# Optimization experiments

Hardware: AMD Instinct MI355X
Metric: run time of the kernel (lower is better)

Reference implementation:

```python
"""Hybrid decoder trunk of DEPTH layers. Each layer computes
  x += 1/2 * SwiGLU(RMSNorm(x))                                   (macaron half-step FFN 1)
  x += W_out . concat[GLA | RG-LRU | RWKV-7 | Mamba-2 SSD](W_in . RMSNorm(x))  (parallel head groups)
  x += 1/2 * SwiGLU(RMSNorm(x))                                   (macaron half-step FFN 2)
followed by one final RMSNorm. Every token mixer is causal (position t reads positions <= t).
Input  x: (BATCH, SEQ, D_MODEL) float32.   Output: (BATCH, SEQ, D_MODEL).
"""
import math
import jax
import jax.numpy as jnp
from jax import lax
import numpy as np

D_MODEL = 1024
BATCH = 2
SEQ = 8192
DEPTH = 4

D_MIX = D_MODEL
W_GROUP = D_MIX // 4
D_FF = 2816
NORM_EPS = 1e-6
GROUP_NORM_EPS = 1e-5
CONV_W = 4

GLA_HEADS = 4
GLA_DK = W_GROUP // 2
GLA_DV = W_GROUP
GLA_HK = GLA_DK // GLA_HEADS
GLA_HV = GLA_DV // GLA_HEADS
GLA_RANK = 16
GLA_GATE_NORM = 16.0
GLA_CHUNK = 64
GLA_COLS = 2 * GLA_DK + 2 * GLA_DV + GLA_RANK

LRU_WIDTH = W_GROUP
LRU_BLOCKS = 4
LRU_BS = LRU_WIDTH // LRU_BLOCKS
LRU_C = 8.0
LRU_COLS = 2 * LRU_WIDTH

RW_WIDTH = W_GROUP
RW_HEADS = 4
RW_HS = RW_WIDTH // RW_HEADS
RW_W_RANK = 16
RW_A_RANK = 16
RW_V_RANK = 8
RW_G_RANK = 32
RW_DECAY_SCALE = math.exp(-0.5)
RW_GN_EPS = 64e-5
RW_COLS = 3 * RW_WIDTH + RW_W_RANK + RW_A_RANK + RW_G_RANK

SSD_DINNER = W_GROUP
SSD_HEADDIM = 64
SSD_HEADS = SSD_DINNER // SSD_HEADDIM
SSD_GROUPS = 2
SSD_DSTATE = 128
SSD_CHUNK = 128
SSD_CONV_DIM = SSD_DINNER + 2 * SSD_GROUPS * SSD_DSTATE
SSD_COLS = SSD_DINNER + SSD_CONV_DIM + SSD_HEADS

N_IN = GLA_COLS + LRU_COLS + RW_COLS + SSD_COLS


def split_cols(p, widths):
    offsets = [int(o) for o in np.cumsum(widths)[:-1]]
    return jnp.split(p, offsets, axis=-1)


def rmsnorm(x, w, eps=NORM_EPS):
    xf = x.astype(jnp.float32)
    y = xf * lax.rsqrt(jnp.mean(xf * xf, axis=-1, keepdims=True) + eps)
    return (y * w.astype(jnp.float32)).astype(x.dtype)


def swiglu(x, w_gate, w_up, w_down):
    return (jax.nn.silu(x @ w_gate) * (x @ w_up)) @ w_down


def causal_conv(x, w, b):
    """Depthwise causal conv y_t = sum_k w[k] * x_{t-K+1+k} + b.  x: (B,S,C), w: (K,C)."""
    k_w, ch = w.shape
    y = lax.conv_general_dilated(
        x, w[:, None, :].astype(x.dtype), window_strides=(1,), padding=[(k_w - 1, 0)],
        dimension_numbers=("NWC", "WIO", "NWC"), feature_group_count=ch)
    return y + b.astype(x.dtype)


def token_shift(x):
    return jnp.pad(x[:, :-1], ((0, 0), (1, 0), (0, 0)))


def gla_chunked(q, k, v, log_a):
    """Chunked causal GLA: S_t = diag(alpha_t) S_{t-1} + k_t^T v_t, o_t = q_t S_t.
    q, k, log_a: (B,S,H,DK); v: (B,S,H,DV). Returns (B,S,H,DV) float32."""
    bsz, seq, heads, dk = q.shape
    dv = v.shape[-1]
    n_chunks = seq // GLA_CHUNK

    def chunks(t):
        return t.astype(jnp.float32).reshape(bsz, n_chunks, GLA_CHUNK, heads, t.shape[-1])

    q, k, v, log_a = chunks(q), chunks(k), chunks(v), chunks(log_a)
    b = jnp.cumsum(log_a, axis=2)
    b_last = b[:, :, -1:]
    q_dec = q * jnp.exp(b)
    k_dec = k * jnp.exp(-b)
    causal = jnp.tril(jnp.ones((GLA_CHUNK, GLA_CHUNK), dtype=bool))
    scores = jnp.where(causal, jnp.einsum("bnihd,bnjhd->bnhij", q_dec, k_dec), 0.0)
    o_intra = jnp.einsum("bnhij,bnjhv->bnihv", scores, v)
    kv_chunk = jnp.einsum("bnjhd,bnjhv->nbhdv", k * jnp.exp(b_last - b), v)
    decay_chunk = jnp.exp(jnp.moveaxis(b_last[:, :, 0], 1, 0))

    def step(state, inp):
        dec, kv = inp
        return dec[..., None] * state + kv, state

    _, s_prev = lax.scan(step, jnp.zeros((bsz, heads, dk, dv), jnp.float32), (decay_chunk, kv_chunk))
    o_inter = jnp.einsum("bnihd,nbhdv->bnihv", q_dec, s_prev)
    return (o_intra + o_inter).reshape(bsz, seq, heads, dv)


def gla_group(p, alpha_up, alpha_bias, norm_w):
    bsz, seq, _ = p.shape
    q, k, v, g, stem = split_cols(p, (GLA_DK, GLA_DK, GLA_DV, GLA_DV, GLA_RANK))
    log_a = jax.nn.log_sigmoid((stem @ alpha_up + alpha_bias).astype(jnp.float32)) / GLA_GATE_NORM
    heads_k = lambda t: t.reshape(bsz, seq, GLA_HEADS, GLA_HK)
    o = gla_chunked(heads_k(q) * (GLA_HK ** -0.5), heads_k(k),
                    v.reshape(bsz, seq, GLA_HEADS, GLA_HV), heads_k(log_a))
    o = rmsnorm(o, norm_w, GROUP_NORM_EPS).reshape(bsz, seq, GLA_DV).astype(p.dtype)
    return o * jax.nn.silu(g)


def _linear_recurrence_combine(left, right):
    a_l, b_l = left
    a_r, b_r = right
    return a_l * a_r, a_r * b_l + b_r


def rglru_group(p, conv_w, conv_b, w_a, b_a, w_x, b_x, lam):
    bsz, seq, _ = p.shape
    xb, gate = split_cols(p, (LRU_WIDTH, LRU_WIDTH))
    xb = causal_conv(xb, conv_w, conv_b)
    xblk = xb.reshape(bsz, seq, LRU_BLOCKS, LRU_BS)
    r = jax.nn.sigmoid(jnp.einsum("bsnk,nkj->bsnj", xblk, w_a).reshape(bsz, seq, LRU_WIDTH) + b_a)
    i = jax.nn.sigmoid(jnp.einsum("bsnk,nkj->bsnj", xblk, w_x).reshape(bsz, seq, LRU_WIDTH) + b_x)
    log_a = -LRU_C * r.astype(jnp.float32) * jax.nn.softplus(-lam.astype(jnp.float32))
    a = jnp.exp(log_a)
    u = jnp.sqrt(-jnp.expm1(2.0 * log_a)) * (i * xb).astype(jnp.float32)
    _, h = lax.associative_scan(_linear_recurrence_combine, (a, u), axis=1)
    return h.astype(p.dtype) * jax.nn.gelu(gate)


def rwkv7_scan(r, w, k, v, a, b):
    """Generalised delta rule per head (state rows = value dim, cols = key dim):
    S_t = S_{t-1} (diag(w_t) + a_t^T b_t) + v_t^T k_t,   y_t = S_t r_t.   Inputs (B,S,H,N)."""
    bsz, _, heads, n = r.shape
    xs = tuple(jnp.moveaxis(t, 1, 0) for t in (r, w, k, v, a, b))

    def step(state, inp):
        r_t, w_t, k_t, v_t, a_t, b_t = inp
        sa = jnp.einsum("bhvk,bhk->bhv", state, a_t)
        state = (state * w_t[:, :, None, :] + sa[..., None] * b_t[:, :, None, :]
                 + v_t[..., None] * k_t[:, :, None, :])
        return state, jnp.einsum("bhvk,bhk->bhv", state, r_t)

    _, y = lax.scan(step, jnp.zeros((bsz, heads, n, n), jnp.float32), xs)
    return jnp.moveaxis(y, 0, 1)


def rwkv7_group(p, mu, w0, w2, a0, a2, g2, k_k, k_a, r_k, gn_w, gn_b, v_first, v_mix):
    bsz, seq, _ = p.shape
    p = p + (token_shift(p) - p) * mu
    r, k, v, s_w, s_a, s_g = split_cols(p, (RW_WIDTH, RW_WIDTH, RW_WIDTH, RW_W_RANK, RW_A_RANK, RW_G_RANK))
    log_w = -RW_DECAY_SCALE * jax.nn.sigmoid((w0 + jnp.tanh(s_w) @ w2).astype(jnp.float32))
    a = jax.nn.sigmoid(a0 + s_a @ a2)
    g = jax.nn.sigmoid(s_g) @ g2
    if v_mix is not None:
        v0, v1, v2 = v_mix
        v = v + (v_first - v) * jax.nn.sigmoid(v0 + (v @ v1) @ v2)
    heads = lambda t: t.astype(jnp.float32).reshape(bsz, seq, RW_HEADS, RW_HS)
    kk = heads(k * k_k)
    kk = kk / jnp.maximum(jnp.sqrt(jnp.sum(kk * kk, axis=-1, keepdims=True)), 1e-12)
    k = k * (1.0 + (a - 1.0) * k_a)
    rh, kh, vh, ah = heads(r), heads(k), heads(v), heads(a)
    y = rwkv7_scan(rh, heads(jnp.exp(log_w)), kh, vh, -kk, kk * ah)
    mean = jnp.mean(y, axis=-1, keepdims=True)
    var = jnp.mean(jnp.square(y - mean), axis=-1, keepdims=True)
    y = ((y - mean) * lax.rsqrt(var + RW_GN_EPS)).reshape(bsz, seq, RW_WIDTH) * gn_w + gn_b
    bonus = jnp.sum(rh * kh * r_k.astype(jnp.float32), axis=-1, keepdims=True) * vh
    y = (y + bonus.reshape(bsz, seq, RW_WIDTH)).astype(p.dtype) * g
    return y, v


def ssd_chunked(x, d_a, b_in, c_in):
    """Chunked SSD: h_t = exp(dA_t) h_{t-1} + B_t^T x_t, y_t = C_t h_t.
    x: (B,S,H,P) (already scaled by dt), d_a: (B,S,H), b_in/c_in: (B,S,G,N). Returns (B,S,H,P)."""
    bsz, seq, heads, hp = x.shape
    groups, n = b_in.shape[2], b_in.shape[3]
    rep = heads // groups
    nc = seq // SSD_CHUNK
    x = x.reshape(bsz, nc, SSD_CHUNK, groups, rep, hp)
    d_a = d_a.reshape(bsz, nc, SSD_CHUNK, groups, rep)
    b_in = b_in.astype(jnp.float32).reshape(bsz, nc, SSD_CHUNK, groups, n)
    c_in = c_in.astype(jnp.float32).reshape(bsz, nc, SSD_CHUNK, groups, n)
    cs = jnp.cumsum(d_a, axis=2)
    seg = cs[:, :, :, None] - cs[:, :, None, :]
    causal = jnp.tril(jnp.ones((SSD_CHUNK, SSD_CHUNK), dtype=bool))[:, :, None, None]
    decay = jnp.exp(jnp.where(causal, seg, -jnp.inf))
    cb = jnp.einsum("bclgn,bcsgn->bclsg", c_in, b_in)
    y_diag = jnp.einsum("bclsgr,bcsgrp->bclgrp", cb[..., None] * decay, x)
    cs_last = cs[:, :, -1]
    x_to_end = x * jnp.exp(cs_last[:, :, None] - cs)[..., None]
    states = jnp.einsum("bcsgn,bcsgrp->cbgrpn", b_in, x_to_end)

    def step(h, inp):
        dec, st = inp
        return dec[..., None, None] * h + st, h

    _, h_prev = lax.scan(step, jnp.zeros((bsz, groups, rep, hp, n), jnp.float32),
                         (jnp.moveaxis(jnp.exp(cs_last), 1, 0), states))
    y_off = jnp.einsum("bclgn,cbgrpn->bclgrp", c_in, h_prev) * jnp.exp(cs)[..., None]
    return (y_diag + y_off).reshape(bsz, seq, heads, hp)


def mamba2_group(p, conv_w, conv_b, dt_bias, a_log, d_skip, norm_w):
    bsz, seq, _ = p.shape
    z, xbc, dt = split_cols(p, (SSD_DINNER, SSD_CONV_DIM, SSD_HEADS))
    xbc = jax.nn.silu(causal_conv(xbc, conv_w, conv_b))
    xs, b_in, c_in = split_cols(xbc, (SSD_DINNER, SSD_GROUPS * SSD_DSTATE, SSD_GROUPS * SSD_DSTATE))
    dt = jax.nn.softplus(dt.astype(jnp.float32) + dt_bias.astype(jnp.float32))
    a = -jnp.exp(a_log.astype(jnp.float32))
    xh = xs.astype(jnp.float32).reshape(bsz, seq, SSD_HEADS, SSD_HEADDIM)
    grp = lambda t: t.reshape(bsz, seq, SSD_GROUPS, SSD_DSTATE)
    y = ssd_chunked(xh * dt[..., None], dt * a, grp(b_in), grp(c_in))
    y = y + d_skip.astype(jnp.float32)[:, None] * xh
    y = y.reshape(bsz, seq, SSD_DINNER) * jax.nn.silu(z.astype(jnp.float32))
    gsz = SSD_DINNER // SSD_GROUPS
    y = rmsnorm(y.reshape(bsz, seq, SSD_GROUPS, gsz), norm_w.reshape(SSD_GROUPS, gsz), GROUP_NORM_EPS)
    return y.reshape(bsz, seq, SSD_DINNER).astype(p.dtype)


def setup_inputs(seed: int = 0) -> dict:
    key = jax.random.key(seed)
    keys = jax.random.split(key, 64)
    counter = [0]

    def nk():
        k = keys[counter[0]]
        counter[0] += 1
        return k

    def nrm(shape, scale):
        return jax.random.normal(nk(), shape, jnp.float32) * scale

    def gain(shape):
        return 1.0 + nrm(shape, 0.02)

    def unif(shape, lo, hi):
        return jax.random.uniform(nk(), shape, jnp.float32, lo, hi)

    L = DEPTH
    lru_s = unif((L, LRU_WIDTH), 0.9, 0.999) ** (1.0 / LRU_C)
    dt0 = jnp.exp(unif((L, SSD_HEADS), math.log(1e-3), math.log(1e-1)))
    return {
        "x": nrm((BATCH, SEQ, D_MODEL), 1.0),
        "ffn1_norm": gain((L, D_MODEL)),
        "ffn1_w_gate": nrm((L, D_MODEL, D_FF), D_MODEL ** -0.5),
        "ffn1_w_up": nrm((L, D_MODEL, D_FF), D_MODEL ** -0.5),
        "ffn1_w_down": nrm((L, D_FF, D_MODEL), D_FF ** -0.5),
        "mix_norm": gain((L, D_MODEL)),
        "w_in": nrm((L, D_MODEL, N_IN), D_MODEL ** -0.5),
        "w_out": nrm((L, D_MIX, D_MODEL), D_MIX ** -0.5),
        "gla_alpha_up": nrm((L, GLA_RANK, GLA_DK), GLA_RANK ** -0.5),
        "gla_alpha_bias": nrm((L, GLA_DK), 0.1),
        "gla_norm": gain((L, GLA_HV)),
        "lru_conv_w": nrm((L, CONV_W, LRU_WIDTH), CONV_W ** -0.5),
        "lru_conv_b": nrm((L, LRU_WIDTH), 0.02),
        "lru_w_a": nrm((L, LRU_BLOCKS, LRU_BS, LRU_BS), LRU_BS ** -0.5),
        "lru_b_a": nrm((L, LRU_WIDTH), 0.02),
        "lru_w_x": nrm((L, LRU_BLOCKS, LRU_BS, LRU_BS), LRU_BS ** -0.5),
        "lru_b_x": nrm((L, LRU_WIDTH), 0.02),
        "lru_lambda": jnp.log(lru_s) - jnp.log1p(-lru_s),
        "rw_mu": unif((L, RW_COLS), 0.0, 1.0),
        "rw_w0": nrm((L, RW_WIDTH), 1.0),
        "rw_w2": nrm((L, RW_W_RANK, RW_WIDTH), RW_W_RANK ** -0.5),
        "rw_a0": nrm((L, RW_WIDTH), 0.1),
        "rw_a2": nrm((L, RW_A_RANK, RW_WIDTH), RW_A_RANK ** -0.5),
        "rw_g2": nrm((L, RW_G_RANK, RW_WIDTH), RW_G_RANK ** -0.5),
        "rw_v0": nrm((L - 1, RW_WIDTH), 0.1),
        "rw_v1": nrm((L - 1, RW_WIDTH, RW_V_RANK), RW_WIDTH ** -0.5),
        "rw_v2": nrm((L - 1, RW_V_RANK, RW_WIDTH), RW_V_RANK ** -0.5),
        "rw_k_k": 0.85 + nrm((L, RW_WIDTH), 0.02),
        "rw_k_a": gain((L, RW_WIDTH)),
        "rw_r_k": nrm((L, RW_HEADS, RW_HS), 0.1),
        "rw_gn_w": gain((L, RW_WIDTH)),
        "rw_gn_b": nrm((L, RW_WIDTH), 0.02),
        "ssd_conv_w": nrm((L, CONV_W, SSD_CONV_DIM), CONV_W ** -0.5),
        "ssd_conv_b": nrm((L, SSD_CONV_DIM), 0.02),
        "ssd_dt_bias": dt0 + jnp.log(-jnp.expm1(-dt0)),
        "ssd_a_log": jnp.log(unif((L, SSD_HEADS), 1.0, 16.0)),
        "ssd_d": gain((L, SSD_HEADS)),
        "ssd_norm": gain((L, SSD_DINNER)),
        "ffn2_norm": gain((L, D_MODEL)),
        "ffn2_w_gate": nrm((L, D_MODEL, D_FF), D_MODEL ** -0.5),
        "ffn2_w_up": nrm((L, D_MODEL, D_FF), D_MODEL ** -0.5),
        "ffn2_w_down": nrm((L, D_FF, D_MODEL), D_FF ** -0.5),
        "final_norm": gain((D_MODEL,)),
    }


def reference(x, ffn1_norm, ffn1_w_gate, ffn1_w_up, ffn1_w_down, mix_norm, w_in, w_out,
              gla_alpha_up, gla_alpha_bias, gla_norm,
              lru_conv_w, lru_conv_b, lru_w_a, lru_b_a, lru_w_x, lru_b_x, lru_lambda,
              rw_mu, rw_w0, rw_w2, rw_a0, rw_a2, rw_g2, rw_v0, rw_v1, rw_v2,
              rw_k_k, rw_k_a, rw_r_k, rw_gn_w, rw_gn_b,
              ssd_conv_w, ssd_conv_b, ssd_dt_bias, ssd_a_log, ssd_d, ssd_norm,
              ffn2_norm, ffn2_w_gate, ffn2_w_up, ffn2_w_down, final_norm):
    v_first = None
    for l in range(DEPTH):
        x = x + 0.5 * swiglu(rmsnorm(x, ffn1_norm[l]), ffn1_w_gate[l], ffn1_w_up[l], ffn1_w_down[l])
        proj = rmsnorm(x, mix_norm[l]) @ w_in[l]
        p_gla, p_lru, p_rw, p_ssd = split_cols(proj, (GLA_COLS, LRU_COLS, RW_COLS, SSD_COLS))
        y_gla = gla_group(p_gla, gla_alpha_up[l], gla_alpha_bias[l], gla_norm[l])
        y_lru = rglru_group(p_lru, lru_conv_w[l], lru_conv_b[l], lru_w_a[l], lru_b_a[l],
                            lru_w_x[l], lru_b_x[l], lru_lambda[l])
        v_mix = None if l == 0 else (rw_v0[l - 1], rw_v1[l - 1], rw_v2[l - 1])
        y_rw, v_rw = rwkv7_group(p_rw, rw_mu[l], rw_w0[l], rw_w2[l], rw_a0[l], rw_a2[l], rw_g2[l],
                                 rw_k_k[l], rw_k_a[l], rw_r_k[l], rw_gn_w[l], rw_gn_b[l], v_first, v_mix)
        if l == 0:
            v_first = v_rw
        y_ssd = mamba2_group(p_ssd, ssd_conv_w[l], ssd_conv_b[l], ssd_dt_bias[l], ssd_a_log[l],
                             ssd_d[l], ssd_norm[l])
        y = jnp.concatenate([y_gla, y_lru, y_rw, y_ssd], axis=-1)
        x = x + y @ w_out[l]
        x = x + 0.5 * swiglu(rmsnorm(x, ffn2_norm[l]), ffn2_w_gate[l], ffn2_w_up[l], ffn2_w_down[l])
    return rmsnorm(x, final_norm)
```

## Files before the change

kernel.hip:

```cpp
#include <hip/hip_runtime.h>
#include <hip/hip_cooperative_groups.h>
#include <cstdio>
#include <cstdint>
namespace cg = cooperative_groups;
namespace pg8 {
#define PG8_LAS __attribute__((address_space(3)))
typedef unsigned short bf16_t;
typedef short bf16x8 __attribute__((ext_vector_type(8)));
typedef float f32x4 __attribute__((ext_vector_type(4)));
typedef unsigned u32x4 __attribute__((ext_vector_type(4)));
constexpr int BM = 256, BK = 64, HALF = 128, HTB = HALF * BK * 2  , STAGE_BYTES = 8 * HTB, NXCD = 8, WGM = 8;

__host__ __device__ __forceinline__ int lds_byte(int r, int c) { const int st = (r >> 4) * 2 + (c >> 5), rr = r & 15, cc = c & 31, ob = rr * 64 + cc * 2; return st * 1024 + (ob ^ (((ob >> 9) & 1) << 5)); }
__host__ __device__ __forceinline__ void stage_rc(int b, int& R, int& C) { const int st = b / 1024, sb = b % 1024, swz = sb ^ (((sb >> 9) & 1) << 5); R = (st >> 1) * 16 + swz / 64; C = (st & 1) * 32 + (swz % 64) / 2; }
__host__ __device__ __forceinline__ int perm32(int rho) { const int n = rho >> 4, i = rho & 15; return 8 * (i >> 2) + 4 * n + (i & 3); }

struct Unit { int pm, pn; };
struct Gemm { const bf16_t* A; const bf16_t* Bt; int M, N, K; };

struct StaticOrder {
    int nM, nN, nwg, G, c;
    __host__ __device__ void init(int M, int N, int G_, int c_) { nM = M / BM; nN = N / BM; nwg = nM * nN; G = G_; c = c_; }
    __host__ __device__ bool next(int i, Unit& u) const {
        const long L = (long)i * G + c; if (L >= nwg) return false;
        int wgid = (int)L; { const int q = nwg / NXCD, r = nwg % NXCD, xcd = wgid % NXCD, off = wgid / NXCD; wgid = (xcd < r ? xcd * (q + 1) : r * (q + 1) + (xcd - r) * q) + off; }
        const int nig = WGM * nN, gid = wgid / nig, fm = gid * WGM, gsz = (nM - fm) < WGM ? (nM - fm) : WGM;
        u.pm = fm + ((wgid % nig) % gsz); u.pn = (wgid % nig) / gsz; return true;
    }
    __device__ __forceinline__ void a_ready(const Unit&) const {}
    __device__ __forceinline__ void done(const Unit&) const {}
};

__device__ __forceinline__ unsigned cvt_pk_bf16(float lo, float hi) { unsigned r; asm volatile("v_cvt_pk_bf16_f32 %0, %1, %2" : "=v"(r) : "v"(lo), "v"(hi)); return r; }
typedef float f32x2 __attribute__((ext_vector_type(2)));
template <class Epi, class Sched, bool ALIGN_EPI = false, bool SP2 = false>
__device__ __forceinline__ void gemm_phase(PG8_LAS unsigned char* lds, const Gemm g, const Sched& S, const Epi& E) {
    int tid_ = threadIdx.x; asm volatile("" : "+v"(tid_));
    const int tid = tid_, wid = __builtin_amdgcn_readfirstlane(tid >> 6), lane = tid & 63, wr = wid >> 2, wc = wid & 3, fr = lane & 15, fq = lane >> 4;
    const int K = g.K, nt = K / BK;
    unsigned voffA[2], voffB[2];
#pragma unroll
    for (int i = 0; i < 2; ++i) { int R, C; stage_rc(tid * 16 + i * 8192, R, C); const int Rb = Epi::PERM ? ((R & ~31) + perm32(R & 31)) : R;
        voffA[i] = (unsigned)(R * K + C) * 2u; voffB[i] = (unsigned)(Rb * K + C) * 2u; }
    const size_t kstep = (size_t)(BK * 2);
    const size_t hstep = (size_t)HALF * K * 2;
    const size_t tstep = 2 * hstep;
    const unsigned ldsw = (unsigned)wid * 1024u;
    const int aoff = lds_byte(wr * 64 + fr, fq * 8), boff = lds_byte(wc * 32 + fr, fq * 8);
#define PG8_SA(b, h) (((b) * 2 + (h)) * HTB)
#define PG8_SB(b, h) ((4 + (b) * 2 + (h)) * HTB)
#define PG8_STAGE(bufoff, gbase, voff) do { _Pragma("unroll") for (int _i = 0; _i < 2; ++_i) \
        __builtin_amdgcn_global_load_lds((const unsigned*)((const char*)(gbase) + (voff)[_i]), (PG8_LAS unsigned*)(lds + (bufoff) + ldsw + _i * 8192), 16, 0, 0); } while (0)
#define PG8_LDA(dst, b, h) do { _Pragma("unroll") for (int m = 0; m < 4; ++m) _Pragma("unroll") for (int k = 0; k < 2; ++k) dst[m][k] = *(const PG8_LAS bf16x8*)(lds + PG8_SA(b, h) + aoff + m * 2048 + k * 1024); } while (0)
#define PG8_LDB(dst, b, h) do { _Pragma("unroll") for (int n = 0; n < 2; ++n) _Pragma("unroll") for (int k = 0; k < 2; ++k) dst[n][k] = *(const PG8_LAS bf16x8*)(lds + PG8_SB(b, h) + boff + n * 2048 + k * 1024); } while (0)
#define PG8_MMA(ai, bj, At, Bt) do { __builtin_amdgcn_s_setprio(1); _Pragma("unroll") for (int m = 0; m < 4; ++m) _Pragma("unroll") for (int n = 0; n < 2; ++n) _Pragma("unroll") for (int k = 0; k < 2; ++k) \
        acc[ai][bj][m][n] = __builtin_amdgcn_mfma_f32_16x16x32_bf16(Bt[n][k], At[m][k], acc[ai][bj][m][n], 0, 0, 0); __builtin_amdgcn_s_setprio(0); } while (0)
#define PG8_WAIT_V(n) asm volatile("s_waitcnt vmcnt(" #n ")" ::: "memory")
#define PG8_WAIT_L(n) asm volatile("s_waitcnt lgkmcnt(" #n ")" ::: "memory")
#define PG8_BAR __builtin_amdgcn_s_barrier()
#define PG8_SCHED __builtin_amdgcn_sched_barrier(0)
    Unit cur, nxt; int ui = 0;
    if (!S.next(0, cur)) return;
    f32x4 acc[2][2][4][2];
#pragma unroll
    for (int a = 0; a < 2; ++a)
#pragma unroll
        for (int b = 0; b < 2; ++b)
#pragma unroll
            for (int m = 0; m < 4; ++m)
#pragma unroll
                for (int n = 0; n < 2; ++n) acc[a][b][m][n] = (f32x4){0.f, 0.f, 0.f, 0.f};
    bf16x8 At[4][2], B0[2][2], B1[2][2];
    const char* cA = (const char*)g.A + (size_t)cur.pm * tstep; const char* cB = (const char*)g.Bt + (size_t)cur.pn * tstep;
    S.a_ready(cur);
    if constexpr (SP2) {
        PG8_STAGE(PG8_SB(0, 0), cB, voffB); PG8_STAGE(PG8_SB(0, 1), cB + hstep, voffB); PG8_STAGE(PG8_SA(0, 0), cA, voffA); PG8_STAGE(PG8_SA(0, 1), cA + hstep, voffA);
        if (wr == 1) PG8_BAR;
        PG8_WAIT_V(2); PG8_BAR;
        PG8_STAGE(PG8_SB(1, 0), cB + kstep, voffB); PG8_STAGE(PG8_SA(1, 0), cA + kstep, voffA); PG8_STAGE(PG8_SB(1, 1), cB + hstep + kstep, voffB);
        PG8_WAIT_V(6); PG8_BAR;
    } else {
        PG8_STAGE(PG8_SB(0, 0), cB, voffB); PG8_STAGE(PG8_SA(0, 0), cA, voffA); PG8_STAGE(PG8_SB(0, 1), cB + hstep, voffB); PG8_STAGE(PG8_SA(0, 1), cA + hstep, voffA);
        if (wr == 1) PG8_BAR;
        PG8_WAIT_V(4); PG8_BAR;
        PG8_STAGE(PG8_SB(1, 0), cB + kstep, voffB); PG8_STAGE(PG8_SA(1, 0), cA + kstep, voffA); PG8_STAGE(PG8_SB(1, 1), cB + hstep + kstep, voffB);
        PG8_WAIT_V(6); PG8_BAR;
    }
    for (;;) {
        const bool has_next = S.next(ui + 1, nxt);
        const char* nA = has_next ? (const char*)g.A + (size_t)nxt.pm * tstep : cA; const char* nB = has_next ? (const char*)g.Bt + (size_t)nxt.pn * tstep : cB;
        for (int t = 0; t < nt; t += 2) {
            const bool last = (t == nt - 2);
            const char* a1 = cA + (size_t)(t + 1) * kstep;
            const char* a2 = last ? nA : cA + (size_t)(t + 2) * kstep; const char* b2 = last ? nB : cB + (size_t)(t + 2) * kstep;
            const char* a3 = a2 + kstep; const char* b3 = b2 + kstep;
            if (last && has_next) S.a_ready(nxt);
            if constexpr (SP2) {
            PG8_LDB(B0, 0, 0); PG8_LDB(B1, 0, 1); PG8_SCHED; PG8_LDA(At, 0, 0); PG8_STAGE(PG8_SA(1, 1), a1 + hstep, voffA);
            PG8_WAIT_V(8); PG8_WAIT_L(0); PG8_BAR; PG8_MMA(0, 0, At, B0); PG8_MMA(0, 1, At, B1); PG8_BAR; PG8_SCHED;
            PG8_LDA(At, 0, 1); PG8_STAGE(PG8_SB(0, 0), b2, voffB); PG8_STAGE(PG8_SB(0, 1), b2 + hstep, voffB); PG8_STAGE(PG8_SA(0, 0), a2, voffA);
            PG8_WAIT_V(8); PG8_WAIT_L(0); PG8_BAR; PG8_MMA(1, 0, At, B0); PG8_MMA(1, 1, At, B1); PG8_BAR; PG8_SCHED;
            PG8_LDB(B0, 1, 0); PG8_LDB(B1, 1, 1); PG8_SCHED; PG8_LDA(At, 1, 0); PG8_STAGE(PG8_SA(0, 1), a2 + hstep, voffA);
            PG8_WAIT_V(8); PG8_WAIT_L(0); PG8_BAR; PG8_MMA(0, 0, At, B0); PG8_MMA(0, 1, At, B1); PG8_BAR; PG8_SCHED;
            PG8_LDA(At, 1, 1); PG8_STAGE(PG8_SB(1, 0), b3, voffB); PG8_STAGE(PG8_SB(1, 1), b3 + hstep, voffB); PG8_STAGE(PG8_SA(1, 0), a3, voffA);
            PG8_WAIT_V(8); PG8_WAIT_L(0); PG8_BAR; PG8_MMA(1, 0, At, B0); PG8_MMA(1, 1, At, B1); PG8_BAR; PG8_SCHED;
            } else {
            PG8_LDB(B0, 0, 0); PG8_SCHED; PG8_LDA(At, 0, 0); PG8_STAGE(PG8_SA(1, 1), a1 + hstep, voffA);
            PG8_WAIT_L(8); PG8_BAR; PG8_WAIT_L(0); PG8_MMA(0, 0, At, B0); PG8_BAR; PG8_SCHED;
            PG8_LDB(B1, 0, 1); PG8_STAGE(PG8_SB(0, 0), b2, voffB);
            PG8_BAR; PG8_WAIT_L(0); PG8_MMA(0, 1, At, B1); PG8_BAR;
            PG8_LDA(At, 0, 1); PG8_STAGE(PG8_SA(0, 0), a2, voffA);
            PG8_BAR; PG8_WAIT_L(0); PG8_MMA(1, 0, At, B0); PG8_BAR; PG8_SCHED;
            PG8_STAGE(PG8_SB(0, 1), b2 + hstep, voffB);
            PG8_WAIT_V(6); PG8_BAR; PG8_MMA(1, 1, At, B1); PG8_BAR;
            PG8_LDB(B0, 1, 0); PG8_SCHED; PG8_LDA(At, 1, 0); PG8_STAGE(PG8_SA(0, 1), a2 + hstep, voffA);
            PG8_WAIT_L(8); PG8_BAR; PG8_WAIT_L(0); PG8_MMA(0, 0, At, B0); PG8_BAR; PG8_SCHED;
            PG8_LDB(B1, 1, 1); PG8_STAGE(PG8_SB(1, 0), b3, voffB);
            PG8_BAR; PG8_WAIT_L(0); PG8_MMA(0, 1, At, B1); PG8_BAR;
            PG8_LDA(At, 1, 1); PG8_STAGE(PG8_SA(1, 0), a3, voffA);
            PG8_BAR; PG8_WAIT_L(0); PG8_MMA(1, 0, At, B0); PG8_BAR; PG8_SCHED;
            PG8_STAGE(PG8_SB(1, 1), b3 + hstep, voffB);
            PG8_WAIT_V(6); PG8_BAR; PG8_MMA(1, 1, At, B1); PG8_BAR;
            }
        }
        if constexpr (ALIGN_EPI) { if (wr == 0) PG8_BAR; }
        if constexpr (!Epi::AFTER_DRAIN) { E(acc, cur, wr, wc, fr, fq); S.done(cur); }
        if (!has_next) break;
#pragma unroll
        for (int a = 0; a < 2; ++a)
#pragma unroll
            for (int b = 0; b < 2; ++b)
#pragma unroll
                for (int m = 0; m < 4; ++m)
#pragma unroll
                    for (int n = 0; n < 2; ++n) acc[a][b][m][n] = (f32x4){0.f, 0.f, 0.f, 0.f};
        cur = nxt; cA = nA; cB = nB; ++ui;
        if constexpr (ALIGN_EPI) { if (wr == 1) PG8_BAR; }
    }
    PG8_WAIT_V(0);
    if constexpr (!ALIGN_EPI) { if (wr == 0) PG8_BAR; }
    PG8_BAR;
    if constexpr (Epi::AFTER_DRAIN) { E.fused(acc, cur, wr, wc, fr, fq, lds, wid, lane); S.done(cur); }
#undef PG8_SA
#undef PG8_SB
#undef PG8_STAGE
#undef PG8_LDA
#undef PG8_LDB
#undef PG8_MMA
#undef PG8_WAIT_V
#undef PG8_WAIT_L
#undef PG8_BAR
#undef PG8_SCHED
}
}
#define LAS __attribute__((address_space(3)))
typedef unsigned short bf16;
typedef float f4 __attribute__((ext_vector_type(4)));
typedef float f2 __attribute__((ext_vector_type(2)));
#define LO2(v) __builtin_shufflevector(v, v, 0, 1)
#define HI2(v) __builtin_shufflevector(v, v, 2, 3)
typedef unsigned u2 __attribute__((ext_vector_type(2)));
typedef unsigned u4 __attribute__((ext_vector_type(4)));
using pg8::f32x4;

constexpr int M = 16384, D = 1024, FF = 2816, NIN = 3156, NINP = 3328, NL = 4, SEQ = 8192;
constexpr int LDS_BYTES = 147456;
constexpr size_t HM = 524288;
constexpr size_t WS_WGU1 = 0, WS_WD1 = 22 * HM, WS_WIN = 33 * HM, WS_WOUT = 46 * HM, WS_WGU2 = 50 * HM, WS_WD2 = 72 * HM;
constexpr size_t MiB = 1048576;
constexpr size_t WS_XB = 42 * MiB;
constexpr size_t WS_OGLA = WS_XB, WS_YRW = WS_XB + 8 * MiB, WS_YSSD = WS_XB + 16 * MiB;
constexpr size_t WS_Y = 74 * MiB;
constexpr size_t WS_PROJ = 106 * MiB;
constexpr size_t WS_VFIRST = 210 * MiB;
constexpr size_t WS_SS = 226 * MiB;
constexpr size_t WS_RWR = 227 * MiB, WS_RWK = 235 * MiB, WS_RWV = 243 * MiB, WS_RWKK = 251 * MiB, WS_RWB = 259 * MiB;
constexpr size_t WS_RWW = 267 * MiB;
constexpr size_t WS_RWG = 283 * MiB;
constexpr size_t WS_RWBON = 291 * MiB;
constexpr size_t WS_XBC = 292 * MiB;
constexpr size_t WS_DT = 316 * MiB, WS_DEC = 317 * MiB;
constexpr size_t WS_LRA = 318 * MiB, WS_LRH = 334 * MiB;
constexpr size_t WS_SEGA = 350 * MiB, WS_SEGH = 351 * MiB, WS_CARRY = 352 * MiB;
constexpr int NCH = 32, CHL = SEQ / NCH;
constexpr size_t WS_RWP = 353 * MiB, WS_RWU = 357 * MiB;
constexpr size_t WS_GLU = 361 * MiB, WS_GLD = 363 * MiB;
constexpr size_t WS_SSU = 364 * MiB, WS_SSD = 372 * MiB;
constexpr size_t WS_CTL = 373 * MiB;
constexpr size_t WS_END = 374 * MiB;

constexpr int PC_GQ = 0, PC_GK = 128, PC_GV = 256, PC_GG = 512, PC_GSTEM = 768, PC_LX = 784, PC_LG = 1040, PC_RW = 1296, PC_SZ = 2128, PC_SXBC = 2384, PC_SDT = 3152;

__device__ __forceinline__ float bf2f(bf16 v) { return __uint_as_float((unsigned)v << 16); }
__device__ __forceinline__ float bflo(unsigned w) { return __uint_as_float(w << 16); }
__device__ __forceinline__ float bfhi(unsigned w) { return __uint_as_float(w & 0xffff0000u); }
__device__ __forceinline__ unsigned pk2(float lo, float hi) { return pg8::cvt_pk_bf16(lo, hi); }
__device__ __forceinline__ float sigmoidf_(float x) { return 1.f / (1.f + __expf(-x)); }
__device__ __forceinline__ float siluf_(float x) { return x / (1.f + __expf(-x)); }
__device__ __forceinline__ float tanhf_(float x) { return 1.f - 2.f / (1.f + __expf(2.f * x)); }
__device__ __forceinline__ float softplusf_(float x) { return fmaxf(x, 0.f) + log1pf(__expf(-fabsf(x))); }
__device__ __forceinline__ float gelu_tanh(float x) { const float u = 0.7978845608028654f * (x + 0.044715f * x * x * x); return 0.5f * x * (1.f + tanhf_(u)); }
__device__ __forceinline__ float wave_sum(float v) {
#pragma unroll
    for (int o = 1; o < 64; o <<= 1) v += __shfl_xor(v, o);
    return v;
}
__device__ __forceinline__ float dpp_mov(float x, const int ctrl_sel) {
    const int v = __builtin_bit_cast(int, x); int r;
    if (ctrl_sel == 0) r = __builtin_amdgcn_update_dpp(0, v, 0xB1, 0xF, 0xF, true);
    else if (ctrl_sel == 1) r = __builtin_amdgcn_update_dpp(0, v, 0x4E, 0xF, 0xF, true);
    else r = __builtin_amdgcn_update_dpp(0, v, 0x141, 0xF, 0xF, true);
    return __builtin_bit_cast(float, r);
}
__device__ __forceinline__ float red8(float x) { x += dpp_mov(x, 0); x += dpp_mov(x, 1); x += dpp_mov(x, 2); return x; }
__device__ __forceinline__ float rstd_row(const float* ss, int row) { const f4 p = *(const f4*)(ss + (size_t)row * 4); return rsqrtf(((p.x + p.y) + (p.z + p.w)) * (1.f / 1024.f) + 1e-6f); }

struct EpiGU {
    static constexpr bool PERM = true, AFTER_DRAIN = true;
    bf16* H; const float* ss;
    __device__ __forceinline__ void fused(f32x4 (&acc)[2][2][4][2], const pg8::Unit& u, int wr, int wc, int fr, int fq, LAS unsigned char* lds, int wid, int lane) const {
#pragma unroll
        for (int ai = 0; ai < 2; ++ai)
#pragma unroll
            for (int m = 0; m < 4; ++m) {
                const int row = u.pm * 256 + ai * 128 + wr * 64 + m * 16 + fr; const float rs = rstd_row(ss, row);
                float hv[8];
#pragma unroll
                for (int n = 0; n < 2; ++n)
#pragma unroll
                    for (int e = 0; e < 4; ++e) { const float g = acc[ai][0][m][n][e] * rs, up = acc[ai][1][m][n][e] * rs; hv[n * 4 + e] = siluf_(g) * up; }
                u4 w; w.x = pk2(hv[0], hv[1]); w.y = pk2(hv[2], hv[3]); w.z = pk2(hv[4], hv[5]); w.w = pk2(hv[6], hv[7]);
                *(u4*)(H + (size_t)row * FF + u.pn * 128 + wc * 32 + 8 * fq) = w;
                asm volatile("" ::: "memory");
            }
    }
};
struct EpiProj {
    static constexpr bool PERM = true, AFTER_DRAIN = true;
    bf16* O; const float* ss;
    __device__ __forceinline__ void fused(f32x4 (&acc)[2][2][4][2], const pg8::Unit& u, int wr, int wc, int fr, int fq, LAS unsigned char* lds, int wid, int lane) const {
#pragma unroll
        for (int ai = 0; ai < 2; ++ai)
#pragma unroll
            for (int m = 0; m < 4; ++m) {
                const int row = u.pm * 256 + ai * 128 + wr * 64 + m * 16 + fr; const float rs = rstd_row(ss, row);
#pragma unroll
                for (int bj = 0; bj < 2; ++bj) { const f32x4 v0 = acc[ai][bj][m][0] * rs, v1 = acc[ai][bj][m][1] * rs;
                    u4 w; w.x = pk2(v0[0], v0[1]); w.y = pk2(v0[2], v0[3]); w.z = pk2(v1[0], v1[1]); w.w = pk2(v1[2], v1[3]);
                    *(u4*)(O + (size_t)row * NINP + u.pn * 256 + bj * 128 + wc * 32 + 8 * fq) = w; }
                asm volatile("" ::: "memory");
            }
    }
};
struct EpiResid {
    static constexpr bool PERM = true, AFTER_DRAIN = true;
    const float* xin; float* xout; bf16* xb; float* ss; float scale;
    __device__ __forceinline__ void fused(f32x4 (&acc)[2][2][4][2], const pg8::Unit& u, int wr, int wc, int fr, int fq, LAS unsigned char* lds, int wid, int lane) const {
        LAS float* P = (LAS float*)lds;
#pragma unroll
        for (int ai = 0; ai < 2; ++ai)
#pragma unroll
            for (int m = 0; m < 4; ++m) {
                const int rt = ai * 128 + wr * 64 + m * 16 + fr; const size_t row = (size_t)u.pm * 256 + rt; float sq = 0.f;
#pragma unroll
                for (int bj = 0; bj < 2; ++bj) { const size_t off = row * D + u.pn * 256 + bj * 128 + wc * 32 + 8 * fq;
                    f32x4 x0 = *(const f32x4*)(xin + off), x1 = *(const f32x4*)(xin + off + 4);
                    x0 += acc[ai][bj][m][0] * scale; x1 += acc[ai][bj][m][1] * scale;
                    *(f32x4*)(xout + off) = x0; *(f32x4*)(xout + off + 4) = x1;
                    u4 w; w.x = pk2(x0[0], x0[1]); w.y = pk2(x0[2], x0[3]); w.z = pk2(x1[0], x1[1]); w.w = pk2(x1[2], x1[3]);
                    *(u4*)(xb + off) = w;
                    sq += (x0[0] * x0[0] + x0[1] * x0[1]) + (x0[2] * x0[2] + x0[3] * x0[3]) + (x1[0] * x1[0] + x1[1] * x1[1]) + (x1[2] * x1[2] + x1[3] * x1[3]); }
                sq += __shfl_xor(sq, 16); sq += __shfl_xor(sq, 32);
                if (fq == 0) P[rt * 4 + wc] = sq;
            }
        __syncthreads();
        const int tid = wid * 64 + lane;
        if (tid < 256) ss[(size_t)(u.pm * 256 + tid) * 4 + u.pn] = (P[tid * 4 + 0] + P[tid * 4 + 1]) + (P[tid * 4 + 2] + P[tid * 4 + 3]);
        __syncthreads();
    }
};
struct OneUnit { pg8::StaticOrder b; int r;
    __device__ __forceinline__ bool next(int i, pg8::Unit& u) const { return i == 0 && b.next(r, u); }
    __device__ __forceinline__ void a_ready(const pg8::Unit&) const {}
    __device__ __forceinline__ void done(const pg8::Unit&) const {} };

__device__ __forceinline__ void tr_item(const float* W, int ldn, int nvalid, int col0, const float* sc, bf16* WT, int K, int row0, int k0, LAS float* scr, int lane) {
    const int c = col0 + (lane & 31);
#pragma unroll 8
    for (int i = 0; i < 32; ++i) { const int kk = 2 * i + (lane >> 5); float v = (c < nvalid) ? W[(size_t)(k0 + kk) * ldn + c] : 0.f; if (sc) v *= sc[k0 + kk]; scr[kk * 33 + (lane & 31)] = v; }
    asm volatile("s_waitcnt lgkmcnt(0)" ::: "memory");
    const int c8 = lane & 7;
#pragma unroll
    for (int j = 0; j < 4; ++j) { const int n = (lane >> 3) + 8 * j; const LAS float* s = scr + (8 * c8) * 33 + n;
        u4 o; o.x = pk2(s[0 * 33], s[1 * 33]); o.y = pk2(s[2 * 33], s[3 * 33]); o.z = pk2(s[4 * 33], s[5 * 33]); o.w = pk2(s[6 * 33], s[7 * 33]);
        *(u4*)(WT + (size_t)(row0 + n) * K + k0 + 8 * c8) = o; }
    asm volatile("s_waitcnt lgkmcnt(0)" ::: "memory");
}
__device__ __forceinline__ void tr_gu(const float* Wg, const float* Wu, const float* nw, bf16* WT, int it, LAS float* scr, int lane) {
    const int kb = it / 176, nb = it % 176, row0 = nb * 32, pn = row0 >> 8, half = (row0 >> 7) & 1, i0 = row0 & 127;
    tr_item(half ? Wu : Wg, FF, FF, pn * 128 + i0, nw, WT, D, row0, kb * 64, scr, lane);
}
__device__ __forceinline__ void phase_convert(const float* const* in, unsigned char* ws, int l, LAS unsigned char* lds, int gw, int NGW, int wave, int lane) {
    LAS float* scr = (LAS float*)(lds + wave * 16384);
    const size_t oFF = (size_t)l * D * FF;
    constexpr int I_GU = 2816, I_D = 1408, I_IN = 1664, I_OUT = 512, NIT = 2 * I_GU + 2 * I_D + I_IN + I_OUT;
    for (int it = gw; it < NIT; it += NGW) {
        int r = it;
        if (r < I_GU) { tr_gu(in[2] + oFF, in[3] + oFF, in[1] + l * D, (bf16*)(ws + WS_WGU1), r, scr, lane); continue; } r -= I_GU;
        if (r < I_D) { tr_item(in[4] + oFF, D, D, (r % 32) * 32, nullptr, (bf16*)(ws + WS_WD1), FF, (r % 32) * 32, (r / 32) * 64, scr, lane); continue; } r -= I_D;
        if (r < I_IN) { tr_item(in[6] + (size_t)l * D * NIN, NIN, NIN, (r % 104) * 32, in[5] + l * D, (bf16*)(ws + WS_WIN), D, (r % 104) * 32, (r / 104) * 64, scr, lane); continue; } r -= I_IN;
        if (r < I_OUT) { tr_item(in[7] + (size_t)l * D * D, D, D, (r % 32) * 32, nullptr, (bf16*)(ws + WS_WOUT), D, (r % 32) * 32, (r / 32) * 64, scr, lane); continue; } r -= I_OUT;
        if (r < I_GU) { tr_gu(in[39] + oFF, in[40] + oFF, in[38] + l * D, (bf16*)(ws + WS_WGU2), r, scr, lane); continue; } r -= I_GU;
        tr_item(in[41] + oFF, D, D, (r % 32) * 32, nullptr, (bf16*)(ws + WS_WD2), FF, (r % 32) * 32, (r / 32) * 64, scr, lane);
    }
}
__device__ __forceinline__ void phase_init_rows(const float* x, bf16* xb, float* ss, int gw, int NGW, int lane) {
    for (int m = gw; m < M; m += NGW) {
        const f4* xr = (const f4*)(x + (size_t)m * D) + lane; float s = 0.f; u2* o = (u2*)(xb + (size_t)m * D) + lane;
#pragma unroll
        for (int j = 0; j < 4; ++j) { const f4 v = xr[64 * j]; s += (v.x * v.x + v.y * v.y) + (v.z * v.z + v.w * v.w); u2 w; w.x = pk2(v.x, v.y); w.y = pk2(v.z, v.w); o[64 * j] = w; }
        s = wave_sum(s);
        if (lane < 4) ss[(size_t)m * 4 + lane] = lane == 0 ? s : 0.f;
    }
}
__device__ __forceinline__ void phase_final(float* x, const float* fw, int gw, int NGW, int lane) {
    for (int m = gw; m < M; m += NGW) {
        f4* xr = (f4*)(x + (size_t)m * D) + lane; f4 v[4]; float s = 0.f;
#pragma unroll
        for (int j = 0; j < 4; ++j) { v[j] = xr[64 * j]; s += (v[j].x * v[j].x + v[j].y * v[j].y) + (v[j].z * v[j].z + v[j].w * v[j].w); }
        const float rs = rsqrtf(wave_sum(s) * (1.f / 1024.f) + 1e-6f);
#pragma unroll
        for (int j = 0; j < 4; ++j) { const f4 w = ((const f4*)fw)[lane + 64 * j]; xr[64 * j] = v[j] * rs * w; }
    }
}
#define XB_TMO      128
#define XB_XCNT(j)  (256  + 64 * (j))
#define XB_XSUB(j)  (1280 + 64 * (j))
#define XB_XGEN(j)  (2304 + 64 * (j))
#define XB_TOP      3328
#define XB_TOPGEN   3392
#define XCD_BAR_WORDS 3456
#define XB_SPIN_CAP (1u << 18)

__device__ __forceinline__ unsigned xb_ld(unsigned* p)              { return __hip_atomic_load(p, __ATOMIC_RELAXED, __HIP_MEMORY_SCOPE_AGENT); }
__device__ __forceinline__ unsigned xb_add(unsigned* p, unsigned v) { return __hip_atomic_fetch_add(p, v, __ATOMIC_RELAXED, __HIP_MEMORY_SCOPE_AGENT); }
__device__ __forceinline__ unsigned xb_xcc_id() { return (unsigned)__builtin_amdgcn_s_getreg((3 << 11) | 20) & 0xFu; }
#define XB_SPIN(cond, bar) do { unsigned _sp = 0; while (cond) { __builtin_amdgcn_s_sleep(1); \
    if ((++_sp & 255u) == 0u) { if (xb_ld(&(bar)[XB_TMO])) break; if (_sp > XB_SPIN_CAP) { atomicAdd(&(bar)[XB_TMO], 1u); break; } } } } while (0)

struct XcdBarrier {
    unsigned* bar; unsigned x;
    volatile LAS unsigned* st;
};

__device__ __forceinline__ XcdBarrier xcd_barrier_post(unsigned* bar, volatile LAS unsigned* st) {
    XcdBarrier b; b.bar = bar; b.x = xb_xcc_id(); b.st = st;
    if (threadIdx.x == 0) (void)xb_add(&bar[XB_XCNT(b.x)], 1u);
    return b;
}
__device__ __forceinline__ void xcd_barrier_complete(unsigned* bar, unsigned x, unsigned& nloc, unsigned& nx) {
    const unsigned G = gridDim.x * gridDim.y * gridDim.z;
    unsigned sum, cnt, mine, sp = 0u;
    for (;;) {
        sum = 0u; cnt = 0u; mine = 0u;
#pragma unroll
        for (unsigned j = 0; j < 16; ++j) { const unsigned c = xb_ld(&bar[XB_XCNT(j)]); sum += c; cnt += (c > 0u) ? 1u : 0u; mine = (j == x) ? c : mine; }
        if (sum == G) break;
        __builtin_amdgcn_s_sleep(1);
        if ((++sp & 255u) == 0u) { if (xb_ld(&bar[XB_TMO])) break; if (sp > XB_SPIN_CAP) { atomicAdd(&bar[XB_TMO], 1u); break; } }
    }
    nloc = mine > 0u ? mine : 1u; nx = cnt > 0u ? cnt : 1u;
}

__device__ __forceinline__ void xcd_barrier(const XcdBarrier& b) {
    asm volatile("s_waitcnt vmcnt(0)" ::: "memory");
    __syncthreads();
    if (threadIdx.x == 0) {
        unsigned* bar = b.bar;
        __builtin_amdgcn_s_waitcnt(0);
        unsigned nloc = b.st[0], nx = b.st[1];
        if (nloc == 0u) { xcd_barrier_complete(bar, b.x, nloc, nx); b.st[0] = nloc; b.st[1] = nx; }
        const unsigned old = xb_add(&bar[XB_XSUB(b.x)], 1u);
        const unsigned gen = old / nloc;
        if (old + 1u == (gen + 1u) * nloc) {
            __builtin_amdgcn_fence(__ATOMIC_RELEASE, "agent");
            asm volatile("s_waitcnt vmcnt(0)" ::: "memory");
            const unsigned og = xb_add(&bar[XB_TOP], 1u);
            const unsigned tg = og / nx;
            if (og + 1u == (tg + 1u) * nx) xb_add(&bar[XB_TOPGEN], 1u);
            else XB_SPIN(xb_ld(&bar[XB_TOPGEN]) == tg, bar);
            __builtin_amdgcn_fence(__ATOMIC_ACQUIRE, "agent");
            xb_add(&bar[XB_XGEN(b.x)], 1u);
            asm volatile("s_waitcnt vmcnt(0)" ::: "memory");
        } else {
            XB_SPIN(xb_ld(&bar[XB_XGEN(b.x)]) == gen, bar);
            __builtin_amdgcn_fence(__ATOMIC_ACQUIRE, "agent");
            asm volatile("s_waitcnt vmcnt(0)" ::: "memory");
        }
    }
    __syncthreads();
}
__device__ __forceinline__ void prep_lru(const float* const* in, unsigned char* ws, int l, int item, LAS unsigned char* lds, int tid) {
    const bf16* PROJ = (const bf16*)(ws + WS_PROJ); LAS float* X = (LAS float*)lds; LAS float* G = X + 32 * 256;
    const int t0 = item * 32; const float* cw = in[11] + l * 4 * 256; const float* cb = in[12] + l * 256;
#pragma unroll
    for (int it = 0; it < 2; ++it) { const int idx = tid + it * 512, t = idx >> 5, cv = idx & 31, tok = t0 + t, pos = tok & (SEQ - 1);
        f4 a0 = *(const f4*)(cb + cv * 8), a1 = *(const f4*)(cb + cv * 8 + 4);
#pragma unroll
        for (int k = 0; k < 4; ++k) { u4 x = (u4){0u, 0u, 0u, 0u}; if (pos - 3 + k >= 0) x = *(const u4*)(PROJ + (size_t)(tok - 3 + k) * NINP + PC_LX + cv * 8);
            const f4 w0 = *(const f4*)(cw + k * 256 + cv * 8), w1 = *(const f4*)(cw + k * 256 + cv * 8 + 4);
            a0 += w0 * (f4){bflo(x.x), bfhi(x.x), bflo(x.y), bfhi(x.y)}; a1 += w1 * (f4){bflo(x.z), bfhi(x.z), bflo(x.w), bfhi(x.w)}; }
        *(LAS f4*)(X + t * 256 + cv * 8) = a0; *(LAS f4*)(X + t * 256 + cv * 8 + 4) = a1; }
    __syncthreads();
    const int gsel = tid >> 8, c = tid & 255, blk = c >> 6, j = c & 63;
    { const float* pw = (gsel ? in[15] : in[13]) + (size_t)l * 16384 + blk * 4096 + j; const float bias = (gsel ? in[16] : in[14])[l * 256 + c];
#pragma unroll 1
      for (int kh = 0; kh < 2; ++kh) { float wv[32];
#pragma unroll
          for (int k = 0; k < 32; ++k) wv[k] = pw[(kh * 32 + k) * 64];
#pragma unroll 1
          for (int t = 0; t < 32; ++t) { const LAS f4* xr = (const LAS f4*)(X + t * 256 + blk * 64 + kh * 32); float d0 = 0.f, d1 = 0.f;
#pragma unroll
              for (int k4 = 0; k4 < 8; k4 += 2) { const f4 v = xr[k4], w = xr[k4 + 1];
                  d0 += v.x * wv[4 * k4] + v.y * wv[4 * k4 + 1] + v.z * wv[4 * k4 + 2] + v.w * wv[4 * k4 + 3];
                  d1 += w.x * wv[4 * k4 + 4] + w.y * wv[4 * k4 + 5] + w.z * wv[4 * k4 + 6] + w.w * wv[4 * k4 + 7]; }
              LAS float* gp = G + (gsel * 32 + t) * 256 + c;
              if (kh == 0) *gp = d0 + d1; else *gp = sigmoidf_(*gp + d0 + d1 + bias); } } }
    __syncthreads();
    { const float sp = softplusf_(-in[17][l * 256 + c]);
#pragma unroll 4
      for (int tt = 0; tt < 16; ++tt) { const int t = gsel * 16 + tt; const float r = G[t * 256 + c], ig = G[(32 + t) * 256 + c], la = -8.f * r * sp, av = __expf(la), u = sqrtf(fmaxf(1.f - av * av, 0.f)) * (ig * X[t * 256 + c]);
          G[t * 256 + c] = av; G[(32 + t) * 256 + c] = u; } }
    __syncthreads();
    if (tid < 256) { float h = 0.f, A = 1.f; float* LRA = (float*)(ws + WS_LRA); float* LRH = (float*)(ws + WS_LRH);
#pragma unroll 4
        for (int t = 0; t < 32; ++t) { const float av = G[t * 256 + c], u = G[(32 + t) * 256 + c];
            h = av * h + u; A *= av; const size_t o = (size_t)(t0 + t) * 256 + c; LRA[o] = A; LRH[o] = h; }
        ((float*)(ws + WS_SEGA))[item * 256 + c] = A; ((float*)(ws + WS_SEGH))[item * 256 + c] = h; }
    __syncthreads();
}
__device__ __forceinline__ void prep_ssd(const float* const* in, unsigned char* ws, int l, int item, int tid) {
    const bf16* PROJ = (const bf16*)(ws + WS_PROJ);
    const int t0 = item * 32; const float* cw = in[32] + l * 4 * 768; const float* cb = in[33] + l * 768;
#pragma unroll 2
    for (int it = 0; it < 6; ++it) { const int idx = tid + it * 512, t = idx / 96, cv = idx - t * 96, tok = t0 + t, pos = tok & (SEQ - 1);
        f4 a0 = *(const f4*)(cb + cv * 8), a1 = *(const f4*)(cb + cv * 8 + 4);
#pragma unroll
        for (int k = 0; k < 4; ++k) { u4 x = (u4){0u, 0u, 0u, 0u}; if (pos - 3 + k >= 0) x = *(const u4*)(PROJ + (size_t)(tok - 3 + k) * NINP + PC_SXBC + cv * 8);
            const f4 w0 = *(const f4*)(cw + k * 768 + cv * 8), w1 = *(const f4*)(cw + k * 768 + cv * 8 + 4);
            a0 += w0 * (f4){bflo(x.x), bfhi(x.x), bflo(x.y), bfhi(x.y)}; a1 += w1 * (f4){bflo(x.z), bfhi(x.z), bflo(x.w), bfhi(x.w)}; }
        u4 o; o.x = pk2(siluf_(a0.x), siluf_(a0.y)); o.y = pk2(siluf_(a0.z), siluf_(a0.w)); o.z = pk2(siluf_(a1.x), siluf_(a1.y)); o.w = pk2(siluf_(a1.z), siluf_(a1.w));
        *(u4*)((bf16*)(ws + WS_XBC) + (size_t)tok * 768 + cv * 8) = o; }
    if (tid < 128) { const int t = tid >> 2, hh = tid & 3, tok = t0 + t; const float dt = softplusf_(bf2f(PROJ[(size_t)tok * NINP + PC_SDT + hh]) + in[34][l * 4 + hh]);
        ((float*)(ws + WS_DT))[tok * 4 + hh] = dt; ((float*)(ws + WS_DEC))[tok * 4 + hh] = __expf(-dt * __expf(in[35][l * 4 + hh])); }
}
__device__ __forceinline__ void prep_rw(const float* const* in, unsigned char* ws, int l, int item, LAS unsigned char* lds, int tid) {
    const bf16* PROJ = (const bf16*)(ws + WS_PROJ); LAS float* P = (LAS float*)lds; LAS float* VV = (LAS float*)(lds + 32 * 832 * 4);
    const int t0 = item * 32; const float* mu = in[18] + l * 832;
    LAS float* V1 = VV + 256;
#pragma unroll
    for (int it = 0; it < 7; ++it) { const int idx = tid + it * 512; if (idx < 3328) { const int t = idx / 104, cv = idx - t * 104, tok = t0 + t;
        const bf16* pc = PROJ + (size_t)tok * NINP + PC_RW + cv * 8; const u4 cur = *(const u4*)pc; u4 prv = (u4){0u, 0u, 0u, 0u}; if (tok & (SEQ - 1)) prv = *(const u4*)(pc - NINP);
        const f4 m0 = *(const f4*)(mu + cv * 8), m1 = *(const f4*)(mu + cv * 8 + 4);
        const f4 c0 = (f4){bflo(cur.x), bfhi(cur.x), bflo(cur.y), bfhi(cur.y)}, c1 = (f4){bflo(cur.z), bfhi(cur.z), bflo(cur.w), bfhi(cur.w)};
        const f4 p0 = (f4){bflo(prv.x), bfhi(prv.x), bflo(prv.y), bfhi(prv.y)}, p1 = (f4){bflo(prv.z), bfhi(prv.z), bflo(prv.w), bfhi(prv.w)};
        f4 v0 = c0 + (p0 - c0) * m0, v1 = c1 + (p1 - c1) * m1;
        if (cv == 96 || cv == 97) { v0 = (f4){tanhf_(v0.x), tanhf_(v0.y), tanhf_(v0.z), tanhf_(v0.w)}; v1 = (f4){tanhf_(v1.x), tanhf_(v1.y), tanhf_(v1.z), tanhf_(v1.w)}; }
        else if (cv >= 100) { v0 = (f4){sigmoidf_(v0.x), sigmoidf_(v0.y), sigmoidf_(v0.z), sigmoidf_(v0.w)}; v1 = (f4){sigmoidf_(v1.x), sigmoidf_(v1.y), sigmoidf_(v1.z), sigmoidf_(v1.w)}; }
        *(LAS f4*)(P + t * 832 + cv * 8) = v0; *(LAS f4*)(P + t * 832 + cv * 8 + 4) = v1; } }
    if (l > 0) *(LAS f4*)(V1 + tid * 4) = *(const f4*)(in[25] + (size_t)(l - 1) * 2048 + tid * 4);
    __syncthreads();
    if (l > 0 && tid < 256) { const int t = tid >> 3, j = tid & 7; float s = 0.f;
#pragma unroll 4
        for (int c4 = 0; c4 < 64; ++c4) { const f4 pv = *(const LAS f4*)(P + t * 832 + 512 + 4 * c4); s += pv.x * V1[(4 * c4) * 8 + j] + pv.y * V1[(4 * c4 + 1) * 8 + j] + pv.z * V1[(4 * c4 + 2) * 8 + j] + pv.w * V1[(4 * c4 + 3) * 8 + j]; }
        VV[t * 8 + j] = s; }
    __syncthreads();
    const int half = tid >> 8, c = tid & 255, hh = c >> 6, lane = tid & 63;
    float zw[16], za[16], gg[16], zv[16];
    { const float w0 = in[19][l * 256 + c], a0 = in[21][l * 256 + c], v0 = l > 0 ? in[24][(l - 1) * 256 + c] : 0.f;
#pragma unroll
      for (int tt = 0; tt < 16; ++tt) { zw[tt] = w0; za[tt] = a0; gg[tt] = 0.f; zv[tt] = v0; } }
    const LAS float* ph = P + half * 16 * 832;
    { const float* w2p = in[20] + (size_t)l * 4096 + c; const float* a2p = in[22] + (size_t)l * 4096 + c;
#pragma unroll 1
      for (int j4 = 0; j4 < 4; ++j4) { const float wa = w2p[(4 * j4) * 256], wb = w2p[(4 * j4 + 1) * 256], wc_ = w2p[(4 * j4 + 2) * 256], wd_ = w2p[(4 * j4 + 3) * 256];
          const float aa = a2p[(4 * j4) * 256], ab = a2p[(4 * j4 + 1) * 256], ac = a2p[(4 * j4 + 2) * 256], ad = a2p[(4 * j4 + 3) * 256];
#pragma unroll
          for (int tt = 0; tt < 16; ++tt) { const f4 sw = *(const LAS f4*)(ph + tt * 832 + 768 + 4 * j4), sa = *(const LAS f4*)(ph + tt * 832 + 784 + 4 * j4);
              zw[tt] += sw.x * wa + sw.y * wb + sw.z * wc_ + sw.w * wd_; za[tt] += sa.x * aa + sa.y * ab + sa.z * ac + sa.w * ad; } } }
    { const float* g2p = in[23] + (size_t)l * 8192 + c;
#pragma unroll 1
      for (int j4 = 0; j4 < 8; ++j4) { const float ga = g2p[(4 * j4) * 256], gb = g2p[(4 * j4 + 1) * 256], gc = g2p[(4 * j4 + 2) * 256], gd = g2p[(4 * j4 + 3) * 256];
#pragma unroll
          for (int tt = 0; tt < 16; ++tt) { const f4 sg = *(const LAS f4*)(ph + tt * 832 + 800 + 4 * j4); gg[tt] += sg.x * ga + sg.y * gb + sg.z * gc + sg.w * gd; } } }
    if (l > 0) { const float* v2p = in[26] + (size_t)(l - 1) * 2048 + c;
#pragma unroll 1
      for (int j4 = 0; j4 < 2; ++j4) { const float va = v2p[(4 * j4) * 256], vb = v2p[(4 * j4 + 1) * 256], vc = v2p[(4 * j4 + 2) * 256], vd = v2p[(4 * j4 + 3) * 256];
#pragma unroll
          for (int tt = 0; tt < 16; ++tt) { const f4 sv = *(const LAS f4*)(VV + (half * 16 + tt) * 8 + 4 * j4); zv[tt] += sv.x * va + sv.y * vb + sv.z * vc + sv.w * vd; } } }
    const float kkw = in[27][l * 256 + c], kaw = in[28][l * 256 + c], rkw = in[29][l * 256 + c];
    float* VF = (float*)(ws + WS_VFIRST);
#pragma unroll
    for (int tt = 0; tt < 16; ++tt) { const int t = half * 16 + tt; const size_t o = (size_t)(t0 + t) * 256 + c; const LAS float* pr = P + t * 832;
        const float r = pr[c], k = pr[256 + c]; float v = pr[512 + c];
        const float wd = __expf(-0.6065306597126334f * sigmoidf_(zw[tt])), av = sigmoidf_(za[tt]), g = gg[tt];
        if (l > 0) v = v + (VF[o] - v) * sigmoidf_(zv[tt]); else VF[o] = v;
        float kk = k * kkw; const float nrm = sqrtf(wave_sum(kk * kk)); kk = kk / fmaxf(nrm, 1e-12f);
        const float k2 = k * (1.f + (av - 1.f) * kaw);
        const float bon = wave_sum(r * k2 * rkw);
        ((bf16*)(ws + WS_RWR))[o] = (bf16)pk2(r, 0.f); ((bf16*)(ws + WS_RWK))[o] = (bf16)pk2(k2, 0.f); ((bf16*)(ws + WS_RWV))[o] = (bf16)pk2(v, 0.f);
        ((bf16*)(ws + WS_RWKK))[o] = (bf16)pk2(kk, 0.f); ((bf16*)(ws + WS_RWB))[o] = (bf16)pk2(kk * av, 0.f); ((bf16*)(ws + WS_RWG))[o] = (bf16)pk2(g, 0.f);
        ((float*)(ws + WS_RWW))[o] = wd;
        if (lane == 0) ((float*)(ws + WS_RWBON))[(t0 + t) * 4 + hh] = bon;
        asm volatile("" ::: "memory"); }
    __syncthreads();
}
__device__ __forceinline__ void phase_prep(const float* const* in, unsigned char* ws, int l, LAS unsigned char* lds, int tid) {
    constexpr int N_L = 512, N_R = 512, N_S = 512;
    for (int it = blockIdx.x; it < N_L + N_R + N_S; it += gridDim.x) {
        if (it < N_L) {
#ifndef SKIP_PL
            prep_lru(in, ws, l, it, lds, tid);
#endif
        } else if (it < N_L + N_R) {
#ifndef SKIP_PR
            prep_rw(in, ws, l, it - N_L, lds, tid);
#endif
        } else {
#ifndef SKIP_PS
            prep_ssd(in, ws, l, it - N_L - N_R, tid);
#endif
        }
    }
}

template <int MODE> __device__ __forceinline__ void scan_rw(unsigned char* ws, int item, LAS unsigned char* lds, int tid) {
    LAS float* LW = (LAS float*)lds; LAS float* LKK = LW + 2048; LAS float* LB = LW + 4096; LAS float* LK = LW + 6144; LAS float* LR = LW + 8192; LAS float* LV = LW + 10240; LAS float* LY = LW + 12288;
    const int bh = item / NCH, ch = item % NCH, hh = bh & 3, tokb = (bh >> 2) * SEQ + ch * CHL, nsub = CHL / 32;
    const int st = tid >> 4, sc4 = (tid & 15) * 4, row = tid >> 3, sl = tid & 7;
    const bf16* gR = (const bf16*)(ws + WS_RWR); const bf16* gK = (const bf16*)(ws + WS_RWK); const bf16* gV = (const bf16*)(ws + WS_RWV); const bf16* gKK = (const bf16*)(ws + WS_RWKK); const bf16* gB = (const bf16*)(ws + WS_RWB);
    const float* gW = (const float*)(ws + WS_RWW); bf16* gY = (bf16*)(ws + WS_YRW);
    float* gU = (float*)(ws + WS_RWU) + (size_t)item * 4096 + row * 64 + sl * 8; float* gP = (float*)(ws + WS_RWP) + (size_t)item * 4096 + row * 64 + sl * 8;
    f2 s[4], p[4];
    if (MODE == 1) { const f4 a = *(const f4*)gU, c = *(const f4*)(gU + 4); s[0] = LO2(a); s[1] = HI2(a); s[2] = LO2(c); s[3] = HI2(c); }
    else {
#pragma unroll
        for (int i = 0; i < 4; ++i) { s[i] = (f2){0.f, 0.f}; p[i] = (f2){(sl * 8 + 2 * i == row) ? 1.f : 0.f, (sl * 8 + 2 * i + 1 == row) ? 1.f : 0.f}; } }
    u2 pr, pk, pv, pkk, pb; f4 pw;
    { const size_t o = (size_t)(tokb + st) * 256 + hh * 64 + sc4; if (MODE == 1) pr = *(const u2*)(gR + o); pk = *(const u2*)(gK + o); pv = *(const u2*)(gV + o); pkk = *(const u2*)(gKK + o); pb = *(const u2*)(gB + o); pw = *(const f4*)(gW + o); }
    for (int sub = 0; sub < nsub; ++sub) {
        const int so = st * 64 + sc4;
        *(LAS f4*)(LW + so) = pw; if (MODE == 1) *(LAS f4*)(LR + so) = (f4){bflo(pr.x), bfhi(pr.x), bflo(pr.y), bfhi(pr.y)}; *(LAS f4*)(LK + so) = (f4){bflo(pk.x), bfhi(pk.x), bflo(pk.y), bfhi(pk.y)};
        *(LAS f4*)(LV + so) = (f4){bflo(pv.x), bfhi(pv.x), bflo(pv.y), bfhi(pv.y)}; *(LAS f4*)(LKK + so) = (f4){bflo(pkk.x), bfhi(pkk.x), bflo(pkk.y), bfhi(pkk.y)}; *(LAS f4*)(LB + so) = (f4){bflo(pb.x), bfhi(pb.x), bflo(pb.y), bfhi(pb.y)};
        __syncthreads();
        if (sub + 1 < nsub) { const size_t o = (size_t)(tokb + (sub + 1) * 32 + st) * 256 + hh * 64 + sc4; if (MODE == 1) pr = *(const u2*)(gR + o); pk = *(const u2*)(gK + o); pv = *(const u2*)(gV + o); pkk = *(const u2*)(gKK + o); pb = *(const u2*)(gB + o); pw = *(const f4*)(gW + o); }
        {
            const int ob = sl * 8; f4 w0, w1, a0, a1, b0, b1, k0, k1, r0 = (f4){0.f, 0.f, 0.f, 0.f}, r1 = r0; float vv;
#define RW_LOAD(T) { const int o_ = ((T) & 31) * 64 + ob; w0 = *(const LAS f4*)(LW + o_); w1 = *(const LAS f4*)(LW + o_ + 4); a0 = *(const LAS f4*)(LKK + o_); a1 = *(const LAS f4*)(LKK + o_ + 4); b0 = *(const LAS f4*)(LB + o_); b1 = *(const LAS f4*)(LB + o_ + 4); \
            k0 = *(const LAS f4*)(LK + o_); k1 = *(const LAS f4*)(LK + o_ + 4); if (MODE == 1) { r0 = *(const LAS f4*)(LR + o_); r1 = *(const LAS f4*)(LR + o_ + 4); } vv = LV[((T) & 31) * 64 + row]; }
            RW_LOAD(0)
#pragma unroll 2
            for (int t = 0; t < 32; ++t) {
                const f4 cw0 = w0, cw1 = w1, ca0 = a0, ca1 = a1, cb0 = b0, cb1 = b1, ck0 = k0, ck1 = k1, cr0 = r0, cr1 = r1; const float cv = vv;
                RW_LOAD(t + 1)
                f2 d2 = s[0] * LO2(ca0); d2 = s[1] * HI2(ca0) + d2; d2 = s[2] * LO2(ca1) + d2; d2 = s[3] * HI2(ca1) + d2;
                if (MODE == 0) { f2 e2 = p[0] * LO2(ca0); e2 = p[1] * HI2(ca0) + e2; e2 = p[2] * LO2(ca1) + e2; e2 = p[3] * HI2(ca1) + e2;
                    const float sp = -red8(e2.x + e2.y); const f2 sp2 = (f2){sp, sp};
                    p[0] = p[0] * LO2(cw0) + sp2 * LO2(cb0); p[1] = p[1] * HI2(cw0) + sp2 * HI2(cb0); p[2] = p[2] * LO2(cw1) + sp2 * LO2(cb1); p[3] = p[3] * HI2(cw1) + sp2 * HI2(cb1); }
                const float sa = -red8(d2.x + d2.y); const f2 sa2 = (f2){sa, sa}, cv2 = (f2){cv, cv};
                s[0] = s[0] * LO2(cw0) + sa2 * LO2(cb0) + cv2 * LO2(ck0); s[1] = s[1] * HI2(cw0) + sa2 * HI2(cb0) + cv2 * HI2(ck0);
                s[2] = s[2] * LO2(cw1) + sa2 * LO2(cb1) + cv2 * LO2(ck1); s[3] = s[3] * HI2(cw1) + sa2 * HI2(cb1) + cv2 * HI2(ck1);
                if (MODE == 1) { f2 y2 = s[0] * LO2(cr0); y2 = s[1] * HI2(cr0) + y2; y2 = s[2] * LO2(cr1) + y2; y2 = s[3] * HI2(cr1) + y2;
                    LY[t * 64 + row] = red8(y2.x + y2.y); } }
#undef RW_LOAD
        }
        __syncthreads();
        if (MODE == 1) { const f4 y = *(const LAS f4*)(LY + so); u2 w; w.x = pk2(y.x, y.y); w.y = pk2(y.z, y.w); *(u2*)(gY + (size_t)(tokb + sub * 32 + st) * 256 + hh * 64 + sc4) = w; }
    }
    if (MODE == 0) { *(f4*)gU = (f4){s[0].x, s[0].y, s[1].x, s[1].y}; *(f4*)(gU + 4) = (f4){s[2].x, s[2].y, s[3].x, s[3].y}; *(f4*)gP = (f4){p[0].x, p[0].y, p[1].x, p[1].y}; *(f4*)(gP + 4) = (f4){p[2].x, p[2].y, p[3].x, p[3].y}; }
    __syncthreads();
}
__device__ __forceinline__ void combine_rw(unsigned char* ws, int bh, LAS unsigned char* lds, int tid) {
    LAS float* LP = (LAS float*)lds; LAS float* LS = LP + 4096;
    const int row = tid >> 3, sl = tid & 7; float s[8];
#pragma unroll
    for (int i = 0; i < 8; ++i) s[i] = 0.f;
    const float* gP = (const float*)(ws + WS_RWP) + (size_t)bh * NCH * 4096; float* gU = (float*)(ws + WS_RWU) + (size_t)bh * NCH * 4096 + row * 64 + sl * 8;
    f4 q0 = *(const f4*)(gP + tid * 8), q1 = *(const f4*)(gP + tid * 8 + 4), u0 = *(const f4*)gU, u1 = *(const f4*)(gU + 4);
    for (int c = 0; c < NCH; ++c) {
        *(LAS f4*)(LP + tid * 8) = q0; *(LAS f4*)(LP + tid * 8 + 4) = q1;
        *(LAS f4*)(LS + row * 68 + sl * 8) = (f4){s[0], s[1], s[2], s[3]}; *(LAS f4*)(LS + row * 68 + sl * 8 + 4) = (f4){s[4], s[5], s[6], s[7]};
        *(f4*)(gU + (size_t)c * 4096) = (f4){s[0], s[1], s[2], s[3]}; *(f4*)(gU + (size_t)c * 4096 + 4) = (f4){s[4], s[5], s[6], s[7]};
        float n[8] = {u0.x, u0.y, u0.z, u0.w, u1.x, u1.y, u1.z, u1.w};
        __syncthreads();
        if (c + 1 < NCH) { q0 = *(const f4*)(gP + (size_t)(c + 1) * 4096 + tid * 8); q1 = *(const f4*)(gP + (size_t)(c + 1) * 4096 + tid * 8 + 4); u0 = *(const f4*)(gU + (size_t)(c + 1) * 4096); u1 = *(const f4*)(gU + (size_t)(c + 1) * 4096 + 4); }
#pragma unroll 4
        for (int i4 = 0; i4 < 16; ++i4) { const f4 sv = *(const LAS f4*)(LS + row * 68 + 4 * i4); const float se[4] = {sv.x, sv.y, sv.z, sv.w};
#pragma unroll
            for (int e = 0; e < 4; ++e) { const f4 pa = *(const LAS f4*)(LP + (4 * i4 + e) * 64 + sl * 8), pb = *(const LAS f4*)(LP + (4 * i4 + e) * 64 + sl * 8 + 4);
                n[0] += se[e] * pa.x; n[1] += se[e] * pa.y; n[2] += se[e] * pa.z; n[3] += se[e] * pa.w; n[4] += se[e] * pb.x; n[5] += se[e] * pb.y; n[6] += se[e] * pb.z; n[7] += se[e] * pb.w; } }
#pragma unroll
        for (int i = 0; i < 8; ++i) s[i] = n[i];
        __syncthreads();
    }
}
template <int MODE> __device__ __forceinline__ void scan_gla(const float* const* in, unsigned char* ws, int l, int item, LAS unsigned char* lds, int tid) {
    LAS float* LA = (LAS float*)lds; LAS float* LK = LA + 1024; LAS float* LQ = LA + 2048; LAS float* LV = LA + 3072; LAS float* LO = LA + 5120;
    const bf16* PROJ = (const bf16*)(ws + WS_PROJ); bf16* gO = (bf16*)(ws + WS_OGLA);
    const int bh = item / NCH, ch = item % NCH, hh = bh & 3, tokb = (bh >> 2) * SEQ + ch * CHL, nsub = CHL / 32;
    const int st = tid >> 4, si = tid & 15, vcol = tid >> 3, sl = tid & 7;
    float up0[16], up1[16];
#pragma unroll
    for (int r = 0; r < 16; ++r) { up0[r] = in[8][(l * 16 + r) * 128 + hh * 32 + 2 * si]; up1[r] = in[8][(l * 16 + r) * 128 + hh * 32 + 2 * si + 1]; }
    const float bi0 = in[9][l * 128 + hh * 32 + 2 * si], bi1 = in[9][l * 128 + hh * 32 + 2 * si + 1];
    float* gU = (float*)(ws + WS_GLU) + (size_t)item * 2048 + vcol * 32 + 4 * sl;
    float s[4] = {0.f, 0.f, 0.f, 0.f}, dp[4] = {1.f, 1.f, 1.f, 1.f};
    if (MODE == 1) { const f4 a = *(const f4*)gU; s[0] = a.x; s[1] = a.y; s[2] = a.z; s[3] = a.w; }
    u4 ps0, ps1; unsigned pq = 0, pk; u2 pv;
    { const bf16* p = PROJ + (size_t)(tokb + st) * NINP; ps0 = *(const u4*)(p + PC_GSTEM); ps1 = *(const u4*)(p + PC_GSTEM + 8); if (MODE == 1) pq = *(const unsigned*)(p + PC_GQ + hh * 32 + 2 * si); pk = *(const unsigned*)(p + PC_GK + hh * 32 + 2 * si); pv = *(const u2*)(p + PC_GV + hh * 64 + 4 * si); }
    for (int sub = 0; sub < nsub; ++sub) {
        { const unsigned sw[8] = {ps0.x, ps0.y, ps0.z, ps0.w, ps1.x, ps1.y, ps1.z, ps1.w}; float z0 = bi0, z1 = bi1;
#pragma unroll
          for (int r = 0; r < 8; ++r) { const float e0 = bflo(sw[r]), e1 = bfhi(sw[r]); z0 += e0 * up0[2 * r] + e1 * up0[2 * r + 1]; z1 += e0 * up1[2 * r] + e1 * up1[2 * r + 1]; }
          const float l0 = fminf(z0, 0.f) - log1pf(__expf(-fabsf(z0))), l1 = fminf(z1, 0.f) - log1pf(__expf(-fabsf(z1)));
          const int o = st * 32 + 2 * si; LA[o] = __expf(l0 * 0.0625f); LA[o + 1] = __expf(l1 * 0.0625f); LK[o] = bflo(pk); LK[o + 1] = bfhi(pk); if (MODE == 1) { LQ[o] = bflo(pq); LQ[o + 1] = bfhi(pq); }
          *(LAS f4*)(LV + st * 64 + 4 * si) = (f4){bflo(pv.x), bfhi(pv.x), bflo(pv.y), bfhi(pv.y)}; }
        __syncthreads();
        if (sub + 1 < nsub) { const bf16* p = PROJ + (size_t)(tokb + (sub + 1) * 32 + st) * NINP; ps0 = *(const u4*)(p + PC_GSTEM); ps1 = *(const u4*)(p + PC_GSTEM + 8); if (MODE == 1) pq = *(const unsigned*)(p + PC_GQ + hh * 32 + 2 * si); pk = *(const unsigned*)(p + PC_GK + hh * 32 + 2 * si); pv = *(const u2*)(p + PC_GV + hh * 64 + 4 * si); }
        {   f4 al, kk, qq = (f4){0.f, 0.f, 0.f, 0.f}; float vv;
#define GL_LOAD(T) { const int o_ = ((T) & 31) * 32 + 4 * sl; al = *(const LAS f4*)(LA + o_); kk = *(const LAS f4*)(LK + o_); if (MODE == 1) qq = *(const LAS f4*)(LQ + o_); vv = LV[((T) & 31) * 64 + vcol]; }
            GL_LOAD(0)
#pragma unroll 4
            for (int t = 0; t < 32; ++t) { const f4 ca = al, ck = kk, cq = qq; const float cv = vv;
                GL_LOAD(t + 1)
                s[0] = s[0] * ca.x + ck.x * cv; s[1] = s[1] * ca.y + ck.y * cv; s[2] = s[2] * ca.z + ck.z * cv; s[3] = s[3] * ca.w + ck.w * cv;
                if (MODE == 0) { dp[0] *= ca.x; dp[1] *= ca.y; dp[2] *= ca.z; dp[3] *= ca.w; }
                else { const float o = (s[0] * cq.x + s[1] * cq.y) + (s[2] * cq.z + s[3] * cq.w); LO[t * 64 + vcol] = red8(o) * 0.17677669529663687f; } }
#undef GL_LOAD
        }
        __syncthreads();
        if (MODE == 1) { const f4 y = *(const LAS f4*)(LO + st * 64 + 4 * si); u2 w; w.x = pk2(y.x, y.y); w.y = pk2(y.z, y.w); *(u2*)(gO + (size_t)(tokb + sub * 32 + st) * 256 + hh * 64 + 4 * si) = w; }
    }
    if (MODE == 0) { *(f4*)gU = (f4){s[0], s[1], s[2], s[3]}; if (vcol == 0) *(f4*)((float*)(ws + WS_GLD) + item * 32 + 4 * sl) = (f4){dp[0], dp[1], dp[2], dp[3]}; }
    __syncthreads();
}
template <int MODE> __device__ __forceinline__ void scan_ssd(unsigned char* ws, int item, LAS unsigned char* lds, int tid) {
    LAS float* LB = (LAS float*)lds; LAS float* LC = LB + 4096; LAS float* LX = LB + 8192; LAS float* LD = LB + 10240; LAS float* LY = LB + 10304;
    const bf16* XBC = (const bf16*)(ws + WS_XBC); const float* DT = (const float*)(ws + WS_DT); const float* DEC = (const float*)(ws + WS_DEC); bf16* gY = (bf16*)(ws + WS_YSSD);
    const int bh = item / NCH, ch = item % NCH, hh = bh & 3, tokb = (bh >> 2) * SEQ + ch * CHL, nsub = CHL / 32;
    const int st = tid >> 4, si = tid & 15, p = tid >> 3, sl = tid & 7, g = hh >> 1;
    float* gU = (float*)(ws + WS_SSU) + (size_t)item * 8192 + p * 128 + 16 * sl;
    f2 s[8]; float dprod = 1.f;
#pragma unroll
    for (int i = 0; i < 4; ++i) { f4 a = (f4){0.f, 0.f, 0.f, 0.f}; if (MODE == 1) a = *(const f4*)(gU + 4 * i); s[2 * i] = LO2(a); s[2 * i + 1] = HI2(a); }
    u4 pb, pc = (u4){0u, 0u, 0u, 0u}; u2 px; float pdt, pdec;
    { const size_t tok = tokb + st; const bf16* q = XBC + tok * 768; pb = *(const u4*)(q + 256 + g * 128 + 8 * si); if (MODE == 1) pc = *(const u4*)(q + 512 + g * 128 + 8 * si); px = *(const u2*)(q + hh * 64 + 4 * si); pdt = DT[tok * 4 + hh]; pdec = DEC[tok * 4 + hh]; }
    for (int sub = 0; sub < nsub; ++sub) {
        { const int o = st * 128 + 8 * si;
          *(LAS f4*)(LB + o) = (f4){bflo(pb.x), bfhi(pb.x), bflo(pb.y), bfhi(pb.y)}; *(LAS f4*)(LB + o + 4) = (f4){bflo(pb.z), bfhi(pb.z), bflo(pb.w), bfhi(pb.w)};
          if (MODE == 1) { *(LAS f4*)(LC + o) = (f4){bflo(pc.x), bfhi(pc.x), bflo(pc.y), bfhi(pc.y)}; *(LAS f4*)(LC + o + 4) = (f4){bflo(pc.z), bfhi(pc.z), bflo(pc.w), bfhi(pc.w)}; }
          *(LAS f4*)(LX + st * 64 + 4 * si) = (f4){bflo(px.x) * pdt, bfhi(px.x) * pdt, bflo(px.y) * pdt, bfhi(px.y) * pdt};
          if (si == 0) LD[st] = pdec; }
        __syncthreads();
        if (sub + 1 < nsub) { const size_t tok = tokb + (sub + 1) * 32 + st; const bf16* q = XBC + tok * 768; pb = *(const u4*)(q + 256 + g * 128 + 8 * si); if (MODE == 1) pc = *(const u4*)(q + 512 + g * 128 + 8 * si); px = *(const u2*)(q + hh * 64 + 4 * si); pdt = DT[tok * 4 + hh]; pdec = DEC[tok * 4 + hh]; }
        {   f4 bb[4], cc[4]; float xv, dc;
#pragma unroll
            for (int q4 = 0; q4 < 4; ++q4) cc[q4] = (f4){0.f, 0.f, 0.f, 0.f};
#define SS_LOAD(T) { const int o_ = ((T) & 31) * 128 + 16 * sl; _Pragma("unroll") for (int q4 = 0; q4 < 4; ++q4) { bb[q4] = *(const LAS f4*)(LB + o_ + 4 * q4); if (MODE == 1) cc[q4] = *(const LAS f4*)(LC + o_ + 4 * q4); } xv = LX[((T) & 31) * 64 + p]; dc = LD[(T) & 31]; }
            SS_LOAD(0)
#pragma unroll 2
            for (int t = 0; t < 32; ++t) { f4 cb_[4], cc_[4]; const float cx = xv, cd = dc;
#pragma unroll
                for (int q4 = 0; q4 < 4; ++q4) { cb_[q4] = bb[q4]; cc_[q4] = cc[q4]; }
                SS_LOAD(t + 1)
                if (MODE == 0) dprod *= cd;
                const f2 cd2 = (f2){cd, cd}, cx2 = (f2){cx, cx}; f2 y2 = (f2){0.f, 0.f};
#pragma unroll
                for (int q4 = 0; q4 < 4; ++q4) {
                    s[2 * q4] = s[2 * q4] * cd2 + LO2(cb_[q4]) * cx2; s[2 * q4 + 1] = s[2 * q4 + 1] * cd2 + HI2(cb_[q4]) * cx2;
                    if (MODE == 1) { y2 = s[2 * q4] * LO2(cc_[q4]) + y2; y2 = s[2 * q4 + 1] * HI2(cc_[q4]) + y2; } }
                if (MODE == 1) LY[t * 64 + p] = red8(y2.x + y2.y); }
#undef SS_LOAD
        }
        __syncthreads();
        if (MODE == 1) { const f4 y = *(const LAS f4*)(LY + st * 64 + 4 * si); u2 w; w.x = pk2(y.x, y.y); w.y = pk2(y.z, y.w); *(u2*)(gY + (size_t)(tokb + sub * 32 + st) * 256 + hh * 64 + 4 * si) = w; }
    }
    if (MODE == 0) {
#pragma unroll
        for (int i = 0; i < 4; ++i) *(f4*)(gU + 4 * i) = (f4){s[2 * i].x, s[2 * i].y, s[2 * i + 1].x, s[2 * i + 1].y};
        if (tid == 0) ((float*)(ws + WS_SSD))[item] = dprod; }
    __syncthreads();
}
__device__ __forceinline__ void scan_lru_carry(unsigned char* ws, int tid) {
    const float* SA = (const float*)(ws + WS_SEGA); const float* SH = (const float*)(ws + WS_SEGH); float* CY = (float*)(ws + WS_CARRY);
    const int b = tid >> 8, c = tid & 255; float h = 0.f;
#pragma unroll 8
    for (int sg = 0; sg < 256; ++sg) { const int o = (b * 256 + sg) * 256 + c; CY[o] = h; h = SA[o] * h + SH[o]; }
}
__device__ __forceinline__ void combine_gla(unsigned char* ws, int bh, int tid) {
    float* gU = (float*)(ws + WS_GLU) + (size_t)bh * NCH * 2048 + tid * 4; const float* gD = (const float*)(ws + WS_GLD) + bh * NCH * 32 + (tid & 7) * 4; f4 s = (f4){0.f, 0.f, 0.f, 0.f};
#pragma unroll 4
    for (int c = 0; c < NCH; ++c) { const f4 u = *(const f4*)(gU + (size_t)c * 2048), d = *(const f4*)(gD + c * 32); *(f4*)(gU + (size_t)c * 2048) = s; s = s * d + u; }
}
__device__ __forceinline__ void combine_ssd(unsigned char* ws, int q, int tid) {
    const int bh = q >> 2; float* gU = (float*)(ws + WS_SSU) + (size_t)bh * NCH * 8192 + (q & 3) * 2048 + tid * 4; const float* gD = (const float*)(ws + WS_SSD) + bh * NCH; f4 s = (f4){0.f, 0.f, 0.f, 0.f};
#pragma unroll 4
    for (int c = 0; c < NCH; ++c) { const f4 u = *(const f4*)(gU + (size_t)c * 8192); const float d = gD[c]; *(f4*)(gU + (size_t)c * 8192) = s; s = s * d + u; }
}
template <int MODE> __device__ __forceinline__ void phase_scan(const float* const* in, unsigned char* ws, int l, LAS unsigned char* lds, int tid) {
    constexpr int NI = 8 * NCH;
    for (int it = blockIdx.x; it < 3 * NI + (MODE == 0 ? 1 : 0); it += gridDim.x) {
        if (it < NI) scan_rw<MODE>(ws, it, lds, tid);
        else if (it < 2 * NI) scan_ssd<MODE>(ws, it - NI, lds, tid);
        else if (it < 3 * NI) scan_gla<MODE>(in, ws, l, it - 2 * NI, lds, tid);
        else scan_lru_carry(ws, tid);
    }
}
__device__ __forceinline__ void phase_combine(unsigned char* ws, LAS unsigned char* lds, int tid) {
    for (int it = blockIdx.x; it < 48; it += gridDim.x) {
        if (it < 8) combine_rw(ws, it, lds, tid);
        else if (it < 16) combine_gla(ws, it - 8, tid);
        else combine_ssd(ws, it - 16, tid);
    }
}
__device__ __forceinline__ float red16(float x) { x += __shfl_xor(x, 1); x += __shfl_xor(x, 2); x += __shfl_xor(x, 4); x += __shfl_xor(x, 8); return x; }
__device__ __forceinline__ void phase_post(const float* const* in, unsigned char* ws, int l, int gw, int NGW, int lane) {
    const bf16* PROJ = (const bf16*)(ws + WS_PROJ); bf16* Y = (bf16*)(ws + WS_Y); const int c = 4 * lane, hh = lane >> 4;
    const f4 gnorm = *(const f4*)(in[10] + l * 64 + (c & 63)), gnw = *(const f4*)(in[30] + l * 256 + c), gnb = *(const f4*)(in[31] + l * 256 + c), snw = *(const f4*)(in[37] + l * 256 + c);
    const float dsk = in[36][l * 4 + hh];
    for (int tok = gw; tok < M; tok += NGW) { const bf16* pp = PROJ + (size_t)tok * NINP; const size_t o = (size_t)tok * 256 + c; bf16* yo = Y + (size_t)tok * D + c;
        { const u2 ov = *(const u2*)((const bf16*)(ws + WS_OGLA) + o), gv = *(const u2*)(pp + PC_GG + c);
          const float o0 = bflo(ov.x), o1 = bfhi(ov.x), o2 = bflo(ov.y), o3 = bfhi(ov.y);
          const float rs = rsqrtf(red16((o0 * o0 + o1 * o1) + (o2 * o2 + o3 * o3)) * (1.f / 64.f) + 1e-5f);
          u2 w; w.x = pk2(o0 * rs * gnorm.x * siluf_(bflo(gv.x)), o1 * rs * gnorm.y * siluf_(bfhi(gv.x))); w.y = pk2(o2 * rs * gnorm.z * siluf_(bflo(gv.y)), o3 * rs * gnorm.w * siluf_(bfhi(gv.y))); *(u2*)(yo) = w; }
        { const f4 A = *(const f4*)((const float*)(ws + WS_LRA) + o), H = *(const f4*)((const float*)(ws + WS_LRH) + o), cy = *(const f4*)((const float*)(ws + WS_CARRY) + (size_t)(tok >> 5) * 256 + c);
          const u2 gv = *(const u2*)(pp + PC_LG + c);
          u2 w; w.x = pk2((H.x + A.x * cy.x) * gelu_tanh(bflo(gv.x)), (H.y + A.y * cy.y) * gelu_tanh(bfhi(gv.x))); w.y = pk2((H.z + A.z * cy.z) * gelu_tanh(bflo(gv.y)), (H.w + A.w * cy.w) * gelu_tanh(bfhi(gv.y))); *(u2*)(yo + 256) = w; }
        { const u2 yv = *(const u2*)((const bf16*)(ws + WS_YRW) + o), vv = *(const u2*)((const bf16*)(ws + WS_RWV) + o), gv = *(const u2*)((const bf16*)(ws + WS_RWG) + o);
          const float bon = ((const float*)(ws + WS_RWBON))[tok * 4 + hh];
          float y0 = bflo(yv.x), y1 = bfhi(yv.x), y2 = bflo(yv.y), y3 = bfhi(yv.y);
          const float mean = red16((y0 + y1) + (y2 + y3)) * (1.f / 64.f); y0 -= mean; y1 -= mean; y2 -= mean; y3 -= mean;
          const float rs = rsqrtf(red16((y0 * y0 + y1 * y1) + (y2 * y2 + y3 * y3)) * (1.f / 64.f) + 64e-5f);
          u2 w; w.x = pk2((y0 * rs * gnw.x + gnb.x + bon * bflo(vv.x)) * bflo(gv.x), (y1 * rs * gnw.y + gnb.y + bon * bfhi(vv.x)) * bfhi(gv.x));
          w.y = pk2((y2 * rs * gnw.z + gnb.z + bon * bflo(vv.y)) * bflo(gv.y), (y3 * rs * gnw.w + gnb.w + bon * bfhi(vv.y)) * bfhi(gv.y)); *(u2*)(yo + 512) = w; }
        { const u2 yv = *(const u2*)((const bf16*)(ws + WS_YSSD) + o), xv = *(const u2*)((const bf16*)(ws + WS_XBC) + (size_t)tok * 768 + c), zv = *(const u2*)(pp + PC_SZ + c);
          const float y0 = (bflo(yv.x) + dsk * bflo(xv.x)) * siluf_(bflo(zv.x)), y1 = (bfhi(yv.x) + dsk * bfhi(xv.x)) * siluf_(bfhi(zv.x)), y2 = (bflo(yv.y) + dsk * bflo(xv.y)) * siluf_(bflo(zv.y)), y3 = (bfhi(yv.y) + dsk * bfhi(xv.y)) * siluf_(bfhi(zv.y));
          float q = red16((y0 * y0 + y1 * y1) + (y2 * y2 + y3 * y3)); q += __shfl_xor(q, 16);
          const float rs = rsqrtf(q * (1.f / 128.f) + 1e-5f);
          u2 w; w.x = pk2(y0 * rs * snw.x, y1 * rs * snw.y); w.y = pk2(y2 * rs * snw.z, y3 * rs * snw.w); *(u2*)(yo + 768) = w; }
    }
}
#ifndef PROBE_GEMM
#define PROBE_GEMM 1
#endif
#ifndef PROBE_SCAN
#define PROBE_SCAN 1
#endif
#ifndef PROBE_MISC
#define PROBE_MISC 1
#endif
struct Args { const float* in[43]; float* out; unsigned char* ws; };
template <class Epi> __device__ __forceinline__ void gemm_multi(LAS unsigned char* lds, const pg8::Gemm& g, const Epi& E) {
    pg8::StaticOrder S; S.init(g.M, g.N, (int)gridDim.x, (int)blockIdx.x);
    pg8::gemm_phase<Epi, pg8::StaticOrder, true, true>(lds, g, S, E);
}
template <class Epi> __device__ __forceinline__ void gemm_single(LAS unsigned char* lds, const pg8::Gemm& g, const Epi& E) {
    pg8::StaticOrder S; S.init(g.M, g.N, (int)gridDim.x, (int)blockIdx.x);
    for (int r = 0;; ++r) { pg8::Unit u; if (!S.next(r, u)) break; OneUnit O{S, r}; pg8::gemm_phase<Epi, OneUnit, false, true>(lds, g, O, E); }
}
__global__ void __launch_bounds__(512, 2) fwd(Args a) {
    extern __shared__ __attribute__((aligned(16))) unsigned char lds_raw[];
    LAS unsigned char* lds = (LAS unsigned char*)lds_raw;
    cg::grid_group grid = cg::this_grid();
    unsigned* ctl = (unsigned*)(a.ws + WS_CTL); volatile LAS unsigned* MISC = (volatile LAS unsigned*)(lds + LDS_BYTES - 64);
    if (blockIdx.x == 0) for (int i = threadIdx.x; i < XCD_BAR_WORDS; i += 512) __hip_atomic_store(ctl + i, 0u, __ATOMIC_RELAXED, __HIP_MEMORY_SCOPE_AGENT);
    if (threadIdx.x < 2) MISC[threadIdx.x] = 0u;
    __threadfence();
    grid.sync();
    const XcdBarrier bar = xcd_barrier_post(ctl, MISC);
#define TIDS int tid = threadIdx.x; asm volatile("" : "+v"(tid)); const int lane = tid & 63, wave = __builtin_amdgcn_readfirstlane(tid >> 6), gw = blockIdx.x * 8 + wave, NGW = gridDim.x * 8; (void)lane; (void)gw; (void)NGW;
    unsigned char* ws = a.ws; const float* const* in = a.in; float* X = a.out;
    bf16* XB = (bf16*)(ws + WS_XB); bf16* Y = (bf16*)(ws + WS_Y); bf16* H = (bf16*)(ws + WS_PROJ); bf16* PROJ = (bf16*)(ws + WS_PROJ); float* SS = (float*)(ws + WS_SS);
#pragma unroll 1
    for (int l = 0; l < NL; ++l) {
        for (int rep = 0; rep < PROBE_MISC; ++rep) { TIDS
#ifndef SKIP_CONV
        phase_convert(in, ws, l, lds, gw, NGW, wave, lane);
#endif
        if (l == 0) phase_init_rows(in[0], XB, SS, gw, NGW, lane); }
        xcd_barrier(bar);
#ifndef SKIP_G1
        for (int rep = 0; rep < PROBE_GEMM; ++rep) { pg8::Gemm g{XB, (const bf16*)(ws + WS_WGU1), M, 2 * FF, D}; EpiGU E{H, SS}; gemm_single(lds, g, E); }
#endif
        xcd_barrier(bar);
#ifndef SKIP_G2
        { pg8::Gemm g{H, (const bf16*)(ws + WS_WD1), M, D, FF}; EpiResid E{l == 0 ? in[0] : X, X, XB, SS, 0.5f}; gemm_single(lds, g, E); }
#endif
        xcd_barrier(bar);
#ifndef SKIP_G3
        for (int rep = 0; rep < PROBE_GEMM; ++rep) { pg8::Gemm g{XB, (const bf16*)(ws + WS_WIN), M, NINP, D}; EpiProj E{PROJ, SS}; gemm_single(lds, g, E); }
#endif
        xcd_barrier(bar);
#ifndef SKIP_PREP
        for (int rep = 0; rep < PROBE_MISC; ++rep) { TIDS phase_prep(in, ws, l, lds, tid); }
#endif
        xcd_barrier(bar);
#ifndef SKIP_SCAN
        for (int rep = 0; rep < PROBE_SCAN; ++rep) { TIDS phase_scan<0>(in, ws, l, lds, tid); }
        xcd_barrier(bar);
        { TIDS phase_combine(ws, lds, tid); }
        xcd_barrier(bar);
        for (int rep = 0; rep < PROBE_SCAN; ++rep) { TIDS phase_scan<1>(in, ws, l, lds, tid); }
#endif
        xcd_barrier(bar);
#ifndef SKIP_POST
        for (int rep = 0; rep < PROBE_MISC; ++rep) { TIDS phase_post(in, ws, l, gw, NGW, lane); }
#endif
        xcd_barrier(bar);
#ifndef SKIP_G4
        { pg8::Gemm g{Y, (const bf16*)(ws + WS_WOUT), M, D, D}; EpiResid E{X, X, XB, SS, 1.0f}; gemm_single(lds, g, E); }
#endif
        xcd_barrier(bar);
#ifndef SKIP_G5
        for (int rep = 0; rep < PROBE_GEMM; ++rep) { pg8::Gemm g{XB, (const bf16*)(ws + WS_WGU2), M, 2 * FF, D}; EpiGU E{H, SS}; gemm_single(lds, g, E); }
#endif
        xcd_barrier(bar);
#ifndef SKIP_G6
        { pg8::Gemm g{H, (const bf16*)(ws + WS_WD2), M, D, FF}; EpiResid E{X, X, XB, SS, 0.5f}; gemm_single(lds, g, E); }
#endif
        xcd_barrier(bar);
    }
    { TIDS phase_final(X, in[42], gw, NGW, lane); }
}

extern "C" void kernel_launch(void* const* d_in, const int* in_sizes, int n_in, void* d_out, int out_size, void* d_ws, size_t ws_size, hipStream_t stream) {
    static int grid = 0;
    if (grid == 0) {
        int dev = 0, cus = 0, per_cu = 0;
        (void)hipGetDevice(&dev);
        (void)hipDeviceGetAttribute(&cus, hipDeviceAttributeMultiprocessorCount, dev);
        (void)hipFuncSetAttribute((const void*)fwd, hipFuncAttributeMaxDynamicSharedMemorySize, LDS_BYTES);
        (void)hipOccupancyMaxActiveBlocksPerMultiprocessor(&per_cu, (const void*)fwd, 512, LDS_BYTES);
        if (per_cu < 1) per_cu = 1;
        grid = cus * per_cu;
        if (n_in != 43 || out_size != M * D || ws_size < WS_END) fprintf(stderr, "kernel_launch: unexpected sizes n_in %d out %d ws %zu (need %zu)\n", n_in, out_size, ws_size, (size_t)WS_END);
    }
    Args a{};
    for (int i = 0; i < 43 && i < n_in; ++i) a.in[i] = (const float*)d_in[i];
    a.out = (float*)d_out; a.ws = (unsigned char*)d_ws;
    void* args[] = {&a};
    hipError_t e = hipLaunchCooperativeKernel((const void*)fwd, dim3(grid), dim3(512), args, LDS_BYTES, stream);
    if (e != hipSuccess) fprintf(stderr, "cooperative launch failed: %s (grid %d)\n", hipGetErrorString(e), grid);
}
```

Baseline: 6.450 ms.

## Overlap weight conversion with scan combine phase and parallelize RWKV combine

Moves the per-layer weight transpose/convert work out of its own barrier-separated phase and into the combine phase. Idle blocks convert the next layer's FFN1/W_in weights and the current layer's W_out/FFN2 weights there, and only layer 0's first set is converted up front. The RWKV combine is rewritten so each wave owns one state row and uses readlane broadcasts over 512 waves, replacing 8 blocks that synchronized through LDS. The transpose tiles are widened to 128 columns with float4 loads, and scan-loop __syncthreads are replaced by a lighter LDS-wait plus s_barrier. This is meant to remove a full grid phase per layer and the serial combine bottleneck, at the cost of larger register use (64-float arrays) and more complex cross-layer buffer lifetimes.

```diff
diff --git a/kernel.hip b/kernel.hip
--- a/kernel.hip
+++ b/kernel.hip
@@ -215,6 +215,7 @@
 __device__ __forceinline__ float red8(float x) { x += dpp_mov(x, 0); x += dpp_mov(x, 1); x += dpp_mov(x, 2); return x; }
 __device__ __forceinline__ float rstd_row(const float* ss, int row) { const f4 p = *(const f4*)(ss + (size_t)row * 4); return rsqrtf(((p.x + p.y) + (p.z + p.w)) * (1.f / 1024.f) + 1e-6f); }
 
+__device__ __forceinline__ void lds_barrier() { asm volatile("s_waitcnt lgkmcnt(0)" ::: "memory"); __builtin_amdgcn_s_barrier(); asm volatile("" ::: "memory"); }
 struct EpiGU {
     static constexpr bool PERM = true, AFTER_DRAIN = true;
     bf16* H; const float* ss;
@@ -285,33 +286,36 @@
     __device__ __forceinline__ void done(const pg8::Unit&) const {} };
 
 __device__ __forceinline__ void tr_item(const float* W, int ldn, int nvalid, int col0, const float* sc, bf16* WT, int K, int row0, int k0, LAS float* scr, int lane) {
-    const int c = col0 + (lane & 31);
+    const int c4 = col0 + (lane & 31) * 4; const bool ok = c4 < nvalid;
 #pragma unroll 8
-    for (int i = 0; i < 32; ++i) { const int kk = 2 * i + (lane >> 5); float v = (c < nvalid) ? W[(size_t)(k0 + kk) * ldn + c] : 0.f; if (sc) v *= sc[k0 + kk]; scr[kk * 33 + (lane & 31)] = v; }
+    for (int i = 0; i < 16; ++i) { const int kk = 2 * i + (lane >> 5); f4 v = (f4){0.f, 0.f, 0.f, 0.f}; if (ok) v = *(const f4*)(W + (size_t)(k0 + kk) * ldn + c4); if (sc) v = v * sc[k0 + kk]; *(LAS f4*)(scr + kk * 132 + (lane & 31) * 4) = v; }
     asm volatile("s_waitcnt lgkmcnt(0)" ::: "memory");
-    const int c8 = lane & 7;
-#pragma unroll
-    for (int j = 0; j < 4; ++j) { const int n = (lane >> 3) + 8 * j; const LAS float* s = scr + (8 * c8) * 33 + n;
-        u4 o; o.x = pk2(s[0 * 33], s[1 * 33]); o.y = pk2(s[2 * 33], s[3 * 33]); o.z = pk2(s[4 * 33], s[5 * 33]); o.w = pk2(s[6 * 33], s[7 * 33]);
-        *(u4*)(WT + (size_t)(row0 + n) * K + k0 + 8 * c8) = o; }
+    const int kq = lane & 3;
+#pragma unroll
+    for (int j = 0; j < 8; ++j) { const int n = (lane >> 2) + 16 * j; const LAS float* s = scr + (8 * kq) * 132 + n;
+        u4 o; o.x = pk2(s[0 * 132], s[1 * 132]); o.y = pk2(s[2 * 132], s[3 * 132]); o.z = pk2(s[4 * 132], s[5 * 132]); o.w = pk2(s[6 * 132], s[7 * 132]);
+        *(u4*)(WT + (size_t)(row0 + n) * K + k0 + 8 * kq) = o; }
     asm volatile("s_waitcnt lgkmcnt(0)" ::: "memory");
 }
 __device__ __forceinline__ void tr_gu(const float* Wg, const float* Wu, const float* nw, bf16* WT, int it, LAS float* scr, int lane) {
-    const int kb = it / 176, nb = it % 176, row0 = nb * 32, pn = row0 >> 8, half = (row0 >> 7) & 1, i0 = row0 & 127;
-    tr_item(half ? Wu : Wg, FF, FF, pn * 128 + i0, nw, WT, D, row0, kb * 64, scr, lane);
-}
-__device__ __forceinline__ void phase_convert(const float* const* in, unsigned char* ws, int l, LAS unsigned char* lds, int gw, int NGW, int wave, int lane) {
-    LAS float* scr = (LAS float*)(lds + wave * 16384);
-    const size_t oFF = (size_t)l * D * FF;
-    constexpr int I_GU = 2816, I_D = 1408, I_IN = 1664, I_OUT = 512, NIT = 2 * I_GU + 2 * I_D + I_IN + I_OUT;
-    for (int it = gw; it < NIT; it += NGW) {
+    const int kb = it / 44, nb = it % 44, row0 = nb * 128, pn = row0 >> 8, half = (row0 >> 7) & 1;
+    tr_item(half ? Wu : Wg, FF, FF, pn * 128, nw, WT, D, row0, kb * 32, scr, lane);
+}
+__device__ __forceinline__ void phase_convert(const float* const* in, unsigned char* ws, int l, int sets, LAS unsigned char* lds, int gw, int NGW, int wave, int lane) {
+    LAS float* scr = (LAS float*)(lds + wave * 17408);
+    constexpr int I_GU = 1408, I_D = 704, I_IN = 832, I_OUT = 256, NA = I_GU + I_D + I_IN, NB = I_OUT + I_GU + I_D;
+    const int la = (sets & 4) ? l : l + 1; const bool doA = (sets & 4) || ((sets & 2) && l + 1 < NL), doB = (sets & 1) != 0;
+    const int lo = doA ? 0 : NA, hi = doB ? NA + NB : NA;
+    for (int it = lo + gw; it < hi; it += NGW) {
         int r = it;
-        if (r < I_GU) { tr_gu(in[2] + oFF, in[3] + oFF, in[1] + l * D, (bf16*)(ws + WS_WGU1), r, scr, lane); continue; } r -= I_GU;
-        if (r < I_D) { tr_item(in[4] + oFF, D, D, (r % 32) * 32, nullptr, (bf16*)(ws + WS_WD1), FF, (r % 32) * 32, (r / 32) * 64, scr, lane); continue; } r -= I_D;
-        if (r < I_IN) { tr_item(in[6] + (size_t)l * D * NIN, NIN, NIN, (r % 104) * 32, in[5] + l * D, (bf16*)(ws + WS_WIN), D, (r % 104) * 32, (r / 104) * 64, scr, lane); continue; } r -= I_IN;
-        if (r < I_OUT) { tr_item(in[7] + (size_t)l * D * D, D, D, (r % 32) * 32, nullptr, (bf16*)(ws + WS_WOUT), D, (r % 32) * 32, (r / 32) * 64, scr, lane); continue; } r -= I_OUT;
+        if (r < NA) { const size_t oFF = (size_t)la * D * FF;
+            if (r < I_GU) { tr_gu(in[2] + oFF, in[3] + oFF, in[1] + la * D, (bf16*)(ws + WS_WGU1), r, scr, lane); continue; } r -= I_GU;
+            if (r < I_D) { tr_item(in[4] + oFF, D, D, (r % 8) * 128, nullptr, (bf16*)(ws + WS_WD1), FF, (r % 8) * 128, (r / 8) * 32, scr, lane); continue; } r -= I_D;
+            tr_item(in[6] + (size_t)la * D * NIN, NIN, NIN, (r % 26) * 128, in[5] + la * D, (bf16*)(ws + WS_WIN), D, (r % 26) * 128, (r / 26) * 32, scr, lane); continue; }
+        r -= NA; const size_t oFF = (size_t)l * D * FF;
+        if (r < I_OUT) { tr_item(in[7] + (size_t)l * D * D, D, D, (r % 8) * 128, nullptr, (bf16*)(ws + WS_WOUT), D, (r % 8) * 128, (r / 8) * 32, scr, lane); continue; } r -= I_OUT;
         if (r < I_GU) { tr_gu(in[39] + oFF, in[40] + oFF, in[38] + l * D, (bf16*)(ws + WS_WGU2), r, scr, lane); continue; } r -= I_GU;
-        tr_item(in[41] + oFF, D, D, (r % 32) * 32, nullptr, (bf16*)(ws + WS_WD2), FF, (r % 32) * 32, (r / 32) * 64, scr, lane);
+        tr_item(in[41] + oFF, D, D, (r % 8) * 128, nullptr, (bf16*)(ws + WS_WD2), FF, (r % 8) * 128, (r / 8) * 32, scr, lane);
     }
 }
 __device__ __forceinline__ void phase_init_rows(const float* x, bf16* xb, float* ss, int gw, int NGW, int lane) {
@@ -552,7 +556,7 @@
         const int so = st * 64 + sc4;
         *(LAS f4*)(LW + so) = pw; if (MODE == 1) *(LAS f4*)(LR + so) = (f4){bflo(pr.x), bfhi(pr.x), bflo(pr.y), bfhi(pr.y)}; *(LAS f4*)(LK + so) = (f4){bflo(pk.x), bfhi(pk.x), bflo(pk.y), bfhi(pk.y)};
         *(LAS f4*)(LV + so) = (f4){bflo(pv.x), bfhi(pv.x), bflo(pv.y), bfhi(pv.y)}; *(LAS f4*)(LKK + so) = (f4){bflo(pkk.x), bfhi(pkk.x), bflo(pkk.y), bfhi(pkk.y)}; *(LAS f4*)(LB + so) = (f4){bflo(pb.x), bfhi(pb.x), bflo(pb.y), bfhi(pb.y)};
-        __syncthreads();
+        lds_barrier();
         if (sub + 1 < nsub) { const size_t o = (size_t)(tokb + (sub + 1) * 32 + st) * 256 + hh * 64 + sc4; if (MODE == 1) pr = *(const u2*)(gR + o); pk = *(const u2*)(gK + o); pv = *(const u2*)(gV + o); pkk = *(const u2*)(gKK + o); pb = *(const u2*)(gB + o); pw = *(const f4*)(gW + o); }
         {
             const int ob = sl * 8; f4 w0, w1, a0, a1, b0, b1, k0, k1, r0 = (f4){0.f, 0.f, 0.f, 0.f}, r1 = r0; float vv;
@@ -574,34 +578,31 @@
                     LY[t * 64 + row] = red8(y2.x + y2.y); } }
 #undef RW_LOAD
         }
-        __syncthreads();
+        lds_barrier();
         if (MODE == 1) { const f4 y = *(const LAS f4*)(LY + so); u2 w; w.x = pk2(y.x, y.y); w.y = pk2(y.z, y.w); *(u2*)(gY + (size_t)(tokb + sub * 32 + st) * 256 + hh * 64 + sc4) = w; }
     }
     if (MODE == 0) { *(f4*)gU = (f4){s[0].x, s[0].y, s[1].x, s[1].y}; *(f4*)(gU + 4) = (f4){s[2].x, s[2].y, s[3].x, s[3].y}; *(f4*)gP = (f4){p[0].x, p[0].y, p[1].x, p[1].y}; *(f4*)(gP + 4) = (f4){p[2].x, p[2].y, p[3].x, p[3].y}; }
     __syncthreads();
 }
-__device__ __forceinline__ void combine_rw(unsigned char* ws, int bh, LAS unsigned char* lds, int tid) {
-    LAS float* LP = (LAS float*)lds; LAS float* LS = LP + 4096;
-    const int row = tid >> 3, sl = tid & 7; float s[8];
-#pragma unroll
-    for (int i = 0; i < 8; ++i) s[i] = 0.f;
-    const float* gP = (const float*)(ws + WS_RWP) + (size_t)bh * NCH * 4096; float* gU = (float*)(ws + WS_RWU) + (size_t)bh * NCH * 4096 + row * 64 + sl * 8;
-    f4 q0 = *(const f4*)(gP + tid * 8), q1 = *(const f4*)(gP + tid * 8 + 4), u0 = *(const f4*)gU, u1 = *(const f4*)(gU + 4);
+__device__ __forceinline__ void combine_rw(unsigned char* ws, int w, int lane) {
+    const int bh = w >> 6, row = w & 63;
+    const float* gP = (const float*)(ws + WS_RWP) + (size_t)bh * NCH * 4096 + lane; float* gU = (float*)(ws + WS_RWU) + (size_t)bh * NCH * 4096 + row * 64 + lane;
+    float pc[64], s = 0.f, u = gU[0];
+#pragma unroll
+    for (int i = 0; i < 64; ++i) pc[i] = gP[i * 64];
+#pragma unroll 1
     for (int c = 0; c < NCH; ++c) {
-        *(LAS f4*)(LP + tid * 8) = q0; *(LAS f4*)(LP + tid * 8 + 4) = q1;
-        *(LAS f4*)(LS + row * 68 + sl * 8) = (f4){s[0], s[1], s[2], s[3]}; *(LAS f4*)(LS + row * 68 + sl * 8 + 4) = (f4){s[4], s[5], s[6], s[7]};
-        *(f4*)(gU + (size_t)c * 4096) = (f4){s[0], s[1], s[2], s[3]}; *(f4*)(gU + (size_t)c * 4096 + 4) = (f4){s[4], s[5], s[6], s[7]};
-        float n[8] = {u0.x, u0.y, u0.z, u0.w, u1.x, u1.y, u1.z, u1.w};
-        __syncthreads();
-        if (c + 1 < NCH) { q0 = *(const f4*)(gP + (size_t)(c + 1) * 4096 + tid * 8); q1 = *(const f4*)(gP + (size_t)(c + 1) * 4096 + tid * 8 + 4); u0 = *(const f4*)(gU + (size_t)(c + 1) * 4096); u1 = *(const f4*)(gU + (size_t)(c + 1) * 4096 + 4); }
-#pragma unroll 4
-        for (int i4 = 0; i4 < 16; ++i4) { const f4 sv = *(const LAS f4*)(LS + row * 68 + 4 * i4); const float se[4] = {sv.x, sv.y, sv.z, sv.w};
-#pragma unroll
-            for (int e = 0; e < 4; ++e) { const f4 pa = *(const LAS f4*)(LP + (4 * i4 + e) * 64 + sl * 8), pb = *(const LAS f4*)(LP + (4 * i4 + e) * 64 + sl * 8 + 4);
-                n[0] += se[e] * pa.x; n[1] += se[e] * pa.y; n[2] += se[e] * pa.z; n[3] += se[e] * pa.w; n[4] += se[e] * pb.x; n[5] += se[e] * pb.y; n[6] += se[e] * pb.z; n[7] += se[e] * pb.w; } }
-#pragma unroll
-        for (int i = 0; i < 8; ++i) s[i] = n[i];
-        __syncthreads();
+        float pn[64], un = 0.f; const int cn = (c + 1 < NCH) ? c + 1 : c;
+#pragma unroll
+        for (int i = 0; i < 64; ++i) pn[i] = gP[(size_t)cn * 4096 + i * 64];
+        un = gU[(size_t)cn * 4096];
+        gU[(size_t)c * 4096] = s;
+        float n0 = u, n1 = 0.f; const int si = __builtin_bit_cast(int, s);
+#pragma unroll
+        for (int i = 0; i < 64; i += 2) { n0 += __builtin_bit_cast(float, __builtin_amdgcn_readlane(si, i)) * pc[i]; n1 += __builtin_bit_cast(float, __builtin_amdgcn_readlane(si, i + 1)) * pc[i + 1]; }
+        s = n0 + n1; u = un;
+#pragma unroll
+        for (int i = 0; i < 64; ++i) pc[i] = pn[i];
     }
 }
 template <int MODE> __device__ __forceinline__ void scan_gla(const float* const* in, unsigned char* ws, int l, int item, LAS unsigned char* lds, int tid) {
@@ -625,7 +626,7 @@
           const float l0 = fminf(z0, 0.f) - log1pf(__expf(-fabsf(z0))), l1 = fminf(z1, 0.f) - log1pf(__expf(-fabsf(z1)));
           const int o = st * 32 + 2 * si; LA[o] = __expf(l0 * 0.0625f); LA[o + 1] = __expf(l1 * 0.0625f); LK[o] = bflo(pk); LK[o + 1] = bfhi(pk); if (MODE == 1) { LQ[o] = bflo(pq); LQ[o + 1] = bfhi(pq); }
           *(LAS f4*)(LV + st * 64 + 4 * si) = (f4){bflo(pv.x), bfhi(pv.x), bflo(pv.y), bfhi(pv.y)}; }
-        __syncthreads();
+        lds_barrier();
         if (sub + 1 < nsub) { const bf16* p = PROJ + (size_t)(tokb + (sub + 1) * 32 + st) * NINP; ps0 = *(const u4*)(p + PC_GSTEM); ps1 = *(const u4*)(p + PC_GSTEM + 8); if (MODE == 1) pq = *(const unsigned*)(p + PC_GQ + hh * 32 + 2 * si); pk = *(const unsigned*)(p + PC_GK + hh * 32 + 2 * si); pv = *(const u2*)(p + PC_GV + hh * 64 + 4 * si); }
         {   f4 al, kk, qq = (f4){0.f, 0.f, 0.f, 0.f}; float vv;
 #define GL_LOAD(T) { const int o_ = ((T) & 31) * 32 + 4 * sl; al = *(const LAS f4*)(LA + o_); kk = *(const LAS f4*)(LK + o_); if (MODE == 1) qq = *(const LAS f4*)(LQ + o_); vv = LV[((T) & 31) * 64 + vcol]; }
@@ -638,7 +639,7 @@
                 else { const float o = (s[0] * cq.x + s[1] * cq.y) + (s[2] * cq.z + s[3] * cq.w); LO[t * 64 + vcol] = red8(o) * 0.17677669529663687f; } }
 #undef GL_LOAD
         }
-        __syncthreads();
+        lds_barrier();
         if (MODE == 1) { const f4 y = *(const LAS f4*)(LO + st * 64 + 4 * si); u2 w; w.x = pk2(y.x, y.y); w.y = pk2(y.z, y.w); *(u2*)(gO + (size_t)(tokb + sub * 32 + st) * 256 + hh * 64 + 4 * si) = w; }
     }
     if (MODE == 0) { *(f4*)gU = (f4){s[0], s[1], s[2], s[3]}; if (vcol == 0) *(f4*)((float*)(ws + WS_GLD) + item * 32 + 4 * sl) = (f4){dp[0], dp[1], dp[2], dp[3]}; }
@@ -661,7 +662,7 @@
           if (MODE == 1) { *(LAS f4*)(LC + o) = (f4){bflo(pc.x), bfhi(pc.x), bflo(pc.y), bfhi(pc.y)}; *(LAS f4*)(LC + o + 4) = (f4){bflo(pc.z), bfhi(pc.z), bflo(pc.w), bfhi(pc.w)}; }
           *(LAS f4*)(LX + st * 64 + 4 * si) = (f4){bflo(px.x) * pdt, bfhi(px.x) * pdt, bflo(px.y) * pdt, bfhi(px.y) * pdt};
           if (si == 0) LD[st] = pdec; }
-        __syncthreads();
+        lds_barrier();
         if (sub + 1 < nsub) { const size_t tok = tokb + (sub + 1) * 32 + st; const bf16* q = XBC + tok * 768; pb = *(const u4*)(q + 256 + g * 128 + 8 * si); if (MODE == 1) pc = *(const u4*)(q + 512 + g * 128 + 8 * si); px = *(const u2*)(q + hh * 64 + 4 * si); pdt = DT[tok * 4 + hh]; pdec = DEC[tok * 4 + hh]; }
         {   f4 bb[4], cc[4]; float xv, dc;
 #pragma unroll
@@ -682,7 +683,7 @@
                 if (MODE == 1) LY[t * 64 + p] = red8(y2.x + y2.y); }
 #undef SS_LOAD
         }
-        __syncthreads();
+        lds_barrier();
         if (MODE == 1) { const f4 y = *(const LAS f4*)(LY + st * 64 + 4 * si); u2 w; w.x = pk2(y.x, y.y); w.y = pk2(y.z, y.w); *(u2*)(gY + (size_t)(tokb + sub * 32 + st) * 256 + hh * 64 + 4 * si) = w; }
     }
     if (MODE == 0) {
@@ -716,11 +717,20 @@
         else scan_lru_carry(ws, tid);
     }
 }
-__device__ __forceinline__ void phase_combine(unsigned char* ws, LAS unsigned char* lds, int tid) {
-    for (int it = blockIdx.x; it < 48; it += gridDim.x) {
-        if (it < 8) combine_rw(ws, it, lds, tid);
-        else if (it < 16) combine_gla(ws, it - 8, tid);
-        else combine_ssd(ws, it - 16, tid);
+__device__ __forceinline__ void phase_combine(const float* const* in, unsigned char* ws, int l, LAS unsigned char* lds, int tid) {
+    const int wave = __builtin_amdgcn_readfirstlane(tid >> 6), lane = tid & 63; constexpr int NCW = 104;
+    if ((int)gridDim.x > NCW + 8) {
+        if ((int)blockIdx.x < 64) combine_rw(ws, blockIdx.x * 8 + wave, lane);
+        else if ((int)blockIdx.x < 72) combine_gla(ws, blockIdx.x - 64, tid);
+        else if ((int)blockIdx.x < NCW) combine_ssd(ws, blockIdx.x - 72, tid);
+        else phase_convert(in, ws, l, 3, lds, ((int)blockIdx.x - NCW) * 8 + wave, ((int)gridDim.x - NCW) * 8, wave, lane);
+    } else {
+        for (int it = blockIdx.x; it < NCW; it += gridDim.x) {
+            if (it < 64) combine_rw(ws, it * 8 + wave, lane);
+            else if (it < 72) combine_gla(ws, it - 64, tid);
+            else combine_ssd(ws, it - 72, tid);
+        }
+        phase_convert(in, ws, l, 3, lds, blockIdx.x * 8 + wave, gridDim.x * 8, wave, lane);
     }
 }
 __device__ __forceinline__ float red16(float x) { x += __shfl_xor(x, 1); x += __shfl_xor(x, 2); x += __shfl_xor(x, 4); x += __shfl_xor(x, 8); return x; }
@@ -781,14 +791,10 @@
 #define TIDS int tid = threadIdx.x; asm volatile("" : "+v"(tid)); const int lane = tid & 63, wave = __builtin_amdgcn_readfirstlane(tid >> 6), gw = blockIdx.x * 8 + wave, NGW = gridDim.x * 8; (void)lane; (void)gw; (void)NGW;
     unsigned char* ws = a.ws; const float* const* in = a.in; float* X = a.out;
     bf16* XB = (bf16*)(ws + WS_XB); bf16* Y = (bf16*)(ws + WS_Y); bf16* H = (bf16*)(ws + WS_PROJ); bf16* PROJ = (bf16*)(ws + WS_PROJ); float* SS = (float*)(ws + WS_SS);
+    { TIDS phase_convert(in, ws, 0, 4, lds, gw, NGW, wave, lane); phase_init_rows(in[0], XB, SS, gw, NGW, lane); }
+    xcd_barrier(bar);
 #pragma unroll 1
     for (int l = 0; l < NL; ++l) {
-        for (int rep = 0; rep < PROBE_MISC; ++rep) { TIDS
-#ifndef SKIP_CONV
-        phase_convert(in, ws, l, lds, gw, NGW, wave, lane);
-#endif
-        if (l == 0) phase_init_rows(in[0], XB, SS, gw, NGW, lane); }
-        xcd_barrier(bar);
 #ifndef SKIP_G1
         for (int rep = 0; rep < PROBE_GEMM; ++rep) { pg8::Gemm g{XB, (const bf16*)(ws + WS_WGU1), M, 2 * FF, D}; EpiGU E{H, SS}; gemm_single(lds, g, E); }
 #endif
@@ -808,7 +814,7 @@
 #ifndef SKIP_SCAN
         for (int rep = 0; rep < PROBE_SCAN; ++rep) { TIDS phase_scan<0>(in, ws, l, lds, tid); }
         xcd_barrier(bar);
-        { TIDS phase_combine(ws, lds, tid); }
+        { TIDS phase_combine(in, ws, l, lds, tid); }
         xcd_barrier(bar);
         for (int rep = 0; rep < PROBE_SCAN; ++rep) { TIDS phase_scan<1>(in, ws, l, lds, tid); }
 #endif
```

Measured after the change: 6.049 ms. 1.07x faster.
